# Performance work log

Measured on AMD Instinct MI355X. Metric: run time of the kernel, lower is better.

The kernel has to match this reference:

```python
"""Hybrid chunk-causal streaming-encoder block.

One pre-norm layer: parallel mLSTM (chunkwise matrix memory) and forgetting-attention
branches read the same RMS-normalised input through one combined input projection,
each branch is projected to D_MODEL, branches are merged by per-channel sigmoid gates
computed from the input, then one output projection and a residual add; then a
pre-norm SwiGLU FFN with residual add; one final RMSNorm.

Inputs: x (BATCH, SEQ, D_MODEL) float32; per-layer parameters stacked on a leading DEPTH axis.
Output: (BATCH, SEQ, D_MODEL).
"""
import jax
import jax.numpy as jnp
from jax import lax
import numpy as np

D_MODEL = 1024
BATCH = 8
SEQ = 2048
DEPTH = 1

CHUNK = 64
Q_BLOCK = 128
EPS = 1e-6
H_M = 4
W_M = D_MODEL // 2
DH_M = W_M // H_M
CONV_K = 4
H_F = 8
W_F = D_MODEL // 2
D_FF = (8 * D_MODEL + 3 * 256 - 1) // (3 * 256) * 256
IN_SIZES = (W_M, W_M, W_M, W_M, H_M, H_M, W_F, W_F, W_F, H_F, D_MODEL, D_MODEL)
N_IN = sum(IN_SIZES)
MF_OFF = 4 * W_M + H_M
FF_OFF = 4 * W_M + 2 * H_M + 3 * W_F


def rmsnorm(x, g):
    xf = x.astype(jnp.float32)
    y = xf * lax.rsqrt(jnp.mean(xf * xf, axis=-1, keepdims=True) + EPS)
    return (y * g.astype(jnp.float32)).astype(x.dtype)


def split_heads(t, n_heads):
    b, s, _ = t.shape
    return t.reshape(b, s, n_heads, -1).transpose(0, 2, 1, 3)


def merge_heads(t):
    b, h, s, d = t.shape
    return t.transpose(0, 2, 1, 3).reshape(b, s, h * d)


def causal_depthwise_conv(u, w, b):
    y = lax.conv_general_dilated(
        u, w[:, None, :].astype(u.dtype), window_strides=(1,),
        padding=[(CONV_K - 1, 0)], dimension_numbers=("NWC", "WIO", "NWC"),
        feature_group_count=u.shape[-1])
    return y + b.astype(u.dtype)


def mlstm_chunkwise(q, k, v, log_i, log_f):
    """Stabilised mLSTM, chunkwise-parallel.
    q, k, v: (B, H, S, d) float32; log_i: input-gate preactivation (i = exp(log_i));
    log_f: log sigmoid forget gate; both (B, H, S). Returns (C_t q_t) / max(|n_t.q_t|, 1)."""
    bsz, nh, s, d = q.shape
    nc = s // CHUNK

    def to_chunks(t):
        t = t.reshape(bsz, nh, nc, CHUNK, *t.shape[3:])
        return jnp.moveaxis(t, 2, 0)

    causal = jnp.tril(jnp.ones((CHUNK, CHUNK), dtype=bool))

    def step(carry, inp):
        c_mat, n_vec, m_prev = carry
        qc, kc, vc, ic, fc = inp
        b = jnp.cumsum(fc, axis=-1)
        log_d = jnp.where(causal, b[..., :, None] - b[..., None, :] + ic[..., None, :], -jnp.inf)
        m_inter = b + m_prev[..., None]
        m_t = jnp.maximum(m_inter, jnp.max(log_d, axis=-1))
        a = jnp.exp(m_inter - m_t)
        s_qk = jnp.einsum("bhtd,bhsd->bhts", qc, kc) * jnp.exp(log_d - m_t[..., None])
        num = a[..., None] * jnp.einsum("bhtk,bhkv->bhtv", qc, c_mat) + jnp.einsum("bhts,bhsv->bhtv", s_qk, vc)
        den = a * jnp.einsum("bhtk,bhk->bht", qc, n_vec) + jnp.sum(s_qk, axis=-1)
        h = num / jnp.maximum(jnp.abs(den), jnp.exp(-m_t))[..., None]
        b_last = b[..., -1]
        log_w = b_last[..., None] - b + ic
        m_new = jnp.maximum(b_last + m_prev, jnp.max(log_w, axis=-1))
        decay = jnp.exp(b_last + m_prev - m_new)
        w = jnp.exp(log_w - m_new[..., None])
        c_new = decay[..., None, None] * c_mat + jnp.einsum("bhs,bhsk,bhsv->bhkv", w, kc, vc)
        n_new = decay[..., None] * n_vec + jnp.einsum("bhs,bhsk->bhk", w, kc)
        return (c_new, n_new, m_new), h

    init = (jnp.zeros((bsz, nh, d, d), jnp.float32),
            jnp.zeros((bsz, nh, d), jnp.float32),
            jnp.zeros((bsz, nh), jnp.float32))
    _, hs = lax.scan(step, init, (to_chunks(q), to_chunks(k), to_chunks(v),
                                  to_chunks(log_i), to_chunks(log_f)))
    return jnp.moveaxis(hs, 0, 2).reshape(bsz, nh, s, d)


def forgetting_attention(q, k, v, log_f):
    """FoX: softmax attention with logit[t,s] += sum_{s<j<=t} log f_j, per-frame causal.
    q, k, v: (B, H, S, d) float32; log_f: (B, H, S). Swept in Q_BLOCK query blocks over causal key prefixes."""
    s = q.shape[2]
    scale = q.shape[-1] ** -0.5
    cum = jnp.cumsum(log_f, axis=-1)
    outs = []
    for blk in range(s // Q_BLOCK):
        lo = blk * Q_BLOCK
        hi = lo + Q_BLOCK
        logits = (jnp.einsum("bhtd,bhsd->bhts", q[:, :, lo:hi], k[:, :, :hi]) * scale
                  + (cum[:, :, lo:hi, None] - cum[:, :, None, :hi]))
        mask = (lo + jnp.arange(Q_BLOCK))[:, None] >= jnp.arange(hi)[None, :]
        p = jax.nn.softmax(jnp.where(mask, logits, -jnp.inf), axis=-1)
        outs.append(jnp.einsum("bhts,bhsd->bhtd", p, v[:, :, :hi]))
    return jnp.concatenate(outs, axis=2)


def swiglu(h, w_gate, w_up, w_down):
    return (jax.nn.silu(h @ w_gate) * (h @ w_up)) @ w_down


def setup_inputs(seed: int = 0) -> dict:
    key = jax.random.key(seed)
    ks = jax.random.split(key, 16)

    def dense(k, shape, fan_in):
        return jax.random.normal(k, shape, jnp.float32) * fan_in ** -0.5

    def gain(k, shape):
        return 1.0 + 0.02 * jax.random.normal(k, shape, jnp.float32)

    x = jax.random.normal(ks[0], (BATCH, SEQ, D_MODEL), jnp.float32)
    norm1_g = gain(ks[1], (DEPTH, D_MODEL))
    w_in = dense(ks[2], (DEPTH, D_MODEL, N_IN), D_MODEL)
    b_in = 0.02 * jax.random.normal(ks[3], (DEPTH, N_IN), jnp.float32)
    b_in = b_in.at[:, MF_OFF:MF_OFF + H_M].add(jnp.linspace(3.0, 6.0, H_M))
    b_in = b_in.at[:, FF_OFF:FF_OFF + H_F].add(jnp.linspace(2.0, 6.0, H_F))
    conv_w = dense(ks[4], (DEPTH, CONV_K, 2 * W_M), CONV_K)
    conv_b = 0.02 * jax.random.normal(ks[5], (DEPTH, 2 * W_M), jnp.float32)
    mlstm_norm_g = gain(ks[6], (DEPTH, W_M))
    w_br_mlstm = dense(ks[7], (DEPTH, W_M, D_MODEL), W_M)
    w_br_fox = dense(ks[8], (DEPTH, W_F, D_MODEL), W_F)
    w_out = dense(ks[9], (DEPTH, D_MODEL, D_MODEL), D_MODEL)
    norm2_g = gain(ks[10], (DEPTH, D_MODEL))
    w_gate = dense(ks[11], (DEPTH, D_MODEL, D_FF), D_MODEL)
    w_up = dense(ks[12], (DEPTH, D_MODEL, D_FF), D_MODEL)
    w_down = dense(ks[13], (DEPTH, D_FF, D_MODEL), D_FF)
    norm_f_g = gain(ks[14], (D_MODEL,))
    return {"x": x, "norm1_g": norm1_g, "w_in": w_in, "b_in": b_in,
            "conv_w": conv_w, "conv_b": conv_b, "mlstm_norm_g": mlstm_norm_g,
            "w_br_mlstm": w_br_mlstm, "w_br_fox": w_br_fox, "w_out": w_out,
            "norm2_g": norm2_g, "w_gate": w_gate, "w_up": w_up, "w_down": w_down,
            "norm_f_g": norm_f_g}


def reference(x, norm1_g, w_in, b_in, conv_w, conv_b, mlstm_norm_g, w_br_mlstm,
              w_br_fox, w_out, norm2_g, w_gate, w_up, w_down, norm_f_g):
    f32 = jnp.float32
    split_points = np.cumsum(IN_SIZES)[:-1].tolist()
    for l in range(DEPTH):
        h = rmsnorm(x, norm1_g[l])
        z = h @ w_in[l] + b_in[l]
        mq, mk, mv, mo, mi, mf, fq, fk, fv, ff, gm, gf = jnp.split(z, split_points, axis=-1)

        qk = jax.nn.silu(causal_depthwise_conv(jnp.concatenate([mq, mk], axis=-1), conv_w[l], conv_b[l]))
        mq, mk = qk[..., :W_M], qk[..., W_M:]
        hm = mlstm_chunkwise(
            split_heads(mq, H_M).astype(f32),
            split_heads(mk, H_M).astype(f32) * DH_M ** -0.5,
            split_heads(mv, H_M).astype(f32),
            mi.astype(f32).transpose(0, 2, 1),
            jax.nn.log_sigmoid(mf.astype(f32)).transpose(0, 2, 1))
        hm = hm * lax.rsqrt(jnp.mean(hm * hm, axis=-1, keepdims=True) + EPS)
        y_m = (merge_heads(hm) * mlstm_norm_g[l].astype(f32)
               * jax.nn.sigmoid(mo.astype(f32))).astype(x.dtype)

        hf = forgetting_attention(
            split_heads(fq, H_F).astype(f32),
            split_heads(fk, H_F).astype(f32),
            split_heads(fv, H_F).astype(f32),
            jax.nn.log_sigmoid(ff.astype(f32)).transpose(0, 2, 1))
        y_f = merge_heads(hf).astype(x.dtype)

        mix = jax.nn.sigmoid(gm) * (y_m @ w_br_mlstm[l]) + jax.nn.sigmoid(gf) * (y_f @ w_br_fox[l])
        x = x + mix @ w_out[l]

        x = x + swiglu(rmsnorm(x, norm2_g[l]), w_gate[l], w_up[l], w_down[l])
    return rmsnorm(x, norm_f_g)
```

## Files before the change

### kernel.hip

```cpp
#include <hip/hip_runtime.h>
#include <hip/hip_cooperative_groups.h>
#include <hip/hip_bf16.h>
#include <cstdio>
#include <cstdint>
#include <cmath>
namespace pg8 {
#define PG8_LAS __attribute__((address_space(3)))
typedef unsigned short bf16_t;
typedef short bf16x8 __attribute__((ext_vector_type(8)));
typedef float f32x4 __attribute__((ext_vector_type(4)));
typedef unsigned u32x4 __attribute__((ext_vector_type(4)));
constexpr int BM = 256, BK = 64, HALF = 128, HTB = HALF * BK * 2  , STAGE_BYTES = 8 * HTB, NXCD = 8, WGM = 8;

__host__ __device__ __forceinline__ int lds_byte(int r, int c) { const int st = (r >> 4) * 2 + (c >> 5), rr = r & 15, cc = c & 31, ob = rr * 64 + cc * 2; return st * 1024 + (ob ^ (((ob >> 9) & 1) << 5)); }
__host__ __device__ __forceinline__ void stage_rc(int b, int& R, int& C) { const int st = b / 1024, sb = b % 1024, swz = sb ^ (((sb >> 9) & 1) << 5); R = (st >> 1) * 16 + swz / 64; C = (st & 1) * 32 + (swz % 64) / 2; }
__host__ __device__ __forceinline__ int perm32(int rho) { const int n = rho >> 4, i = rho & 15; return 8 * (i >> 2) + 4 * n + (i & 3); }

struct Unit { int pm, pn; };
struct Gemm { const bf16_t* A; const bf16_t* Bt; int M, N, K; };

struct StaticOrder {
    int nM, nN, nwg, G, c;
    __host__ __device__ void init(int M, int N, int G_, int c_) { nM = M / BM; nN = N / BM; nwg = nM * nN; G = G_; c = c_; }
    __host__ __device__ bool next(int i, Unit& u) const {
        const long L = (long)i * G + c; if (L >= nwg) return false;
        int wgid = (int)L; { const int q = nwg / NXCD, r = nwg % NXCD, xcd = wgid % NXCD, off = wgid / NXCD; wgid = (xcd < r ? xcd * (q + 1) : r * (q + 1) + (xcd - r) * q) + off; }
        const int nig = WGM * nN, gid = wgid / nig, fm = gid * WGM, gsz = (nM - fm) < WGM ? (nM - fm) : WGM;
        u.pm = fm + ((wgid % nig) % gsz); u.pn = (wgid % nig) / gsz; return true;
    }
    __device__ __forceinline__ void a_ready(const Unit&) const {}
    __device__ __forceinline__ void done(const Unit&) const {}
};

__device__ __forceinline__ unsigned cvt_pk_bf16(float lo, float hi) { unsigned r; asm volatile("v_cvt_pk_bf16_f32 %0, %1, %2" : "=v"(r) : "v"(lo), "v"(hi)); return r; }
typedef float f32x2 __attribute__((ext_vector_type(2)));
typedef float f32x2 __attribute__((ext_vector_type(2))); typedef __bf16 bf16x2_t __attribute__((ext_vector_type(2)));
__device__ __forceinline__ unsigned pkbf(float lo, float hi) { f32x2 v = {lo, hi}; bf16x2_t b = __builtin_convertvector(v, bf16x2_t); return __builtin_bit_cast(unsigned, b); }
__device__ __forceinline__ float bflo(unsigned w) { return __uint_as_float(w << 16); }
__device__ __forceinline__ float bfhi(unsigned w) { return __uint_as_float(w & 0xffff0000u); }
__device__ __forceinline__ float sigm(float v) { return 1.0f / (1.0f + __expf(-v)); }
constexpr int ZP = 5632;
constexpr float ATT_C2 = 0.125f * 1.4426950408889634f;
constexpr float RMS_EPS = 1e-6f;
struct EpiInProj {
    static constexpr bool PERM = true, AFTER_DRAIN = false;
    bf16_t* Z; const float* rstd; const float* bias;
    __device__ __forceinline__ void operator()(const f32x4 (&acc)[2][2][4][2], const Unit& u, int wr, int wc, int fr, int fq) const {
        const int colt = u.pn * BM;
        const int srcoff = (colt >= 2048 ? 8 : 0) + (colt >= 3584 ? 8 : 0);
        const float sc = (colt >= 2048 && colt < 2560) ? ATT_C2 : 1.f;
        const int col0 = colt + wc * 32 + 8 * fq;
        f32x4 bv[2][2];
#pragma unroll
        for (int bj = 0; bj < 2; ++bj)
#pragma unroll
            for (int n = 0; n < 2; ++n) bv[bj][n] = *(const f32x4*)(bias + srcoff + col0 + bj * HALF + 4 * n);
#pragma unroll
        for (int ai = 0; ai < 2; ++ai)
#pragma unroll
            for (int m = 0; m < 4; ++m) { const int row = u.pm * BM + ai * HALF + wr * 64 + m * 16 + fr; const float rs = rstd[row]; bf16_t* rowp = Z + (size_t)row * ZP + col0;
#pragma unroll
                for (int bj = 0; bj < 2; ++bj) { const f32x4 v0 = (acc[ai][bj][m][0] * rs + bv[bj][0]) * sc, v1 = (acc[ai][bj][m][1] * rs + bv[bj][1]) * sc;
                    u32x4 w; w.x = pkbf(v0[0], v0[1]); w.y = pkbf(v0[2], v0[3]); w.z = pkbf(v1[0], v1[1]); w.w = pkbf(v1[2], v1[3]);
                    *(u32x4*)(rowp + bj * HALF) = w; } }
    }
};
template <int PASS> struct EpiBranch {
    static constexpr bool PERM = true, AFTER_DRAIN = false;
    bf16_t* mix; const bf16_t* Z;
    __device__ __forceinline__ void operator()(const f32x4 (&acc)[2][2][4][2], const Unit& u, int wr, int wc, int fr, int fq) const {
        const int col0 = u.pn * BM + wc * 32 + 8 * fq;
#pragma unroll
        for (int ai = 0; ai < 2; ++ai)
#pragma unroll
            for (int m = 0; m < 4; ++m) { const int row = u.pm * BM + ai * HALF + wr * 64 + m * 16 + fr;
                const bf16_t* gp = Z + (size_t)row * ZP + (PASS == 0 ? 3584 : 4608) + col0; bf16_t* mp = mix + (size_t)row * 1024 + col0;
#pragma unroll
                for (int bj = 0; bj < 2; ++bj) { const u32x4 g = *(const u32x4*)(gp + bj * HALF); const f32x4 a0 = acc[ai][bj][m][0], a1 = acc[ai][bj][m][1];
                    float v[8];
                    v[0] = sigm(bflo(g.x)) * a0[0]; v[1] = sigm(bfhi(g.x)) * a0[1]; v[2] = sigm(bflo(g.y)) * a0[2]; v[3] = sigm(bfhi(g.y)) * a0[3];
                    v[4] = sigm(bflo(g.z)) * a1[0]; v[5] = sigm(bfhi(g.z)) * a1[1]; v[6] = sigm(bflo(g.w)) * a1[2]; v[7] = sigm(bfhi(g.w)) * a1[3];
                    if (PASS == 1) { const u32x4 p = *(const u32x4*)(mp + bj * HALF);
                        v[0] += bflo(p.x); v[1] += bfhi(p.x); v[2] += bflo(p.y); v[3] += bfhi(p.y); v[4] += bflo(p.z); v[5] += bfhi(p.z); v[6] += bflo(p.w); v[7] += bfhi(p.w); }
                    u32x4 w; w.x = pkbf(v[0], v[1]); w.y = pkbf(v[2], v[3]); w.z = pkbf(v[4], v[5]); w.w = pkbf(v[6], v[7]);
                    *(u32x4*)(mp + bj * HALF) = w; } }
    }
};
struct EpiResid {
    static constexpr bool PERM = false, AFTER_DRAIN = false;
    const float* base; float* out; bf16_t* xb; float* rowss;
    __device__ __forceinline__ void operator()(const f32x4 (&acc)[2][2][4][2], const Unit& u, int wr, int wc, int fr, int fq) const {
        typedef unsigned u32x2v __attribute__((ext_vector_type(2)));
        const int col0 = u.pn * BM + wc * 32 + 4 * fq;
#pragma unroll
        for (int ai = 0; ai < 2; ++ai)
#pragma unroll
            for (int m = 0; m < 4; ++m) { const int row = u.pm * BM + ai * HALF + wr * 64 + m * 16 + fr; const size_t off = (size_t)row * 1024 + col0; float ss = 0.f;
#pragma unroll
                for (int bj = 0; bj < 2; ++bj)
#pragma unroll
                    for (int n = 0; n < 2; ++n) { const f32x4 o = *(const f32x4*)(base + off + bj * HALF + n * 16) + acc[ai][bj][m][n];
                        *(f32x4*)(out + off + bj * HALF + n * 16) = o; ss += (o[0] * o[0] + o[1] * o[1]) + (o[2] * o[2] + o[3] * o[3]);
                        if (xb) { u32x2v w; w.x = pkbf(o[0], o[1]); w.y = pkbf(o[2], o[3]); *(u32x2v*)(xb + off + bj * HALF + n * 16) = w; } }
                ss += __shfl_xor(ss, 16); ss += __shfl_xor(ss, 32);
                if (fq == 0) unsafeAtomicAdd(rowss + row, ss); }
    }
};
struct EpiSwiglu {
    static constexpr bool PERM = true, AFTER_DRAIN = false;
    bf16_t* H; const float* rowss;
    __device__ __forceinline__ void operator()(const f32x4 (&acc)[2][2][4][2], const Unit& u, int wr, int wc, int fr, int fq) const {
        const int col0 = u.pn * HALF + wc * 32 + 8 * fq;
#pragma unroll
        for (int ai = 0; ai < 2; ++ai)
#pragma unroll
            for (int m = 0; m < 4; ++m) { const int row = u.pm * BM + ai * HALF + wr * 64 + m * 16 + fr; const float rs = rsqrtf(rowss[row] * (1.0f / 1024.0f) + RMS_EPS);
                float v[8];
#pragma unroll
                for (int n = 0; n < 2; ++n)
#pragma unroll
                    for (int j = 0; j < 4; ++j) { const float g = acc[ai][0][m][n][j] * rs, up = acc[ai][1][m][n][j] * rs; v[4 * n + j] = g * sigm(g) * up; }
                u32x4 w; w.x = pkbf(v[0], v[1]); w.y = pkbf(v[2], v[3]); w.z = pkbf(v[4], v[5]); w.w = pkbf(v[6], v[7]);
                *(u32x4*)(H + (size_t)row * 2816 + col0) = w; }
    }
};
template <class Epi, class Sched, bool ALIGN_EPI = false, bool SP2 = false>
__device__ __forceinline__ void gemm_phase(PG8_LAS unsigned char* lds, const Gemm g, const Sched& S, const Epi& E) {
    const int tid = threadIdx.x, wid = __builtin_amdgcn_readfirstlane(tid >> 6), lane = tid & 63, wr = wid >> 2, wc = wid & 3, fr = lane & 15, fq = lane >> 4;
    const int K = g.K, nt = K / BK;
    unsigned voffA[2], voffB[2];
#pragma unroll
    for (int i = 0; i < 2; ++i) { int R, C; stage_rc(tid * 16 + i * 8192, R, C); const int Rb = Epi::PERM ? ((R & ~31) + perm32(R & 31)) : R;
        voffA[i] = (unsigned)(R * K + C) * 2u; voffB[i] = (unsigned)(Rb * K + C) * 2u; }
    const size_t kstep = (size_t)(BK * 2);
    const size_t hstep = (size_t)HALF * K * 2;
    const size_t tstep = 2 * hstep;
    const unsigned ldsw = (unsigned)wid * 1024u;
    const int aoff = lds_byte(wr * 64 + fr, fq * 8), boff = lds_byte(wc * 32 + fr, fq * 8);
#define PG8_SA(b, h) (((b) * 2 + (h)) * HTB)
#define PG8_SB(b, h) ((4 + (b) * 2 + (h)) * HTB)
#define PG8_STAGE(bufoff, gbase, voff) do { _Pragma("unroll") for (int _i = 0; _i < 2; ++_i) \
        __builtin_amdgcn_global_load_lds((const unsigned*)((const char*)(gbase) + (voff)[_i]), (PG8_LAS unsigned*)(lds + (bufoff) + ldsw + _i * 8192), 16, 0, 0); } while (0)
#define PG8_LDA(dst, b, h) do { _Pragma("unroll") for (int m = 0; m < 4; ++m) _Pragma("unroll") for (int k = 0; k < 2; ++k) dst[m][k] = *(const PG8_LAS bf16x8*)(lds + PG8_SA(b, h) + aoff + m * 2048 + k * 1024); } while (0)
#define PG8_LDB(dst, b, h) do { _Pragma("unroll") for (int n = 0; n < 2; ++n) _Pragma("unroll") for (int k = 0; k < 2; ++k) dst[n][k] = *(const PG8_LAS bf16x8*)(lds + PG8_SB(b, h) + boff + n * 2048 + k * 1024); } while (0)
#define PG8_MMA(ai, bj, At, Bt) do { __builtin_amdgcn_s_setprio(1); _Pragma("unroll") for (int m = 0; m < 4; ++m) _Pragma("unroll") for (int n = 0; n < 2; ++n) _Pragma("unroll") for (int k = 0; k < 2; ++k) \
        acc[ai][bj][m][n] = __builtin_amdgcn_mfma_f32_16x16x32_bf16(Bt[n][k], At[m][k], acc[ai][bj][m][n], 0, 0, 0); __builtin_amdgcn_s_setprio(0); } while (0)
#define PG8_WAIT_V(n) asm volatile("s_waitcnt vmcnt(" #n ")" ::: "memory")
#define PG8_WAIT_L(n) asm volatile("s_waitcnt lgkmcnt(" #n ")" ::: "memory")
#define PG8_BAR __builtin_amdgcn_s_barrier()
#define PG8_SCHED __builtin_amdgcn_sched_barrier(0)
    Unit cur, nxt; int ui = 0;
    if (!S.next(0, cur)) return;
    f32x4 acc[2][2][4][2];
#pragma unroll
    for (int a = 0; a < 2; ++a)
#pragma unroll
        for (int b = 0; b < 2; ++b)
#pragma unroll
            for (int m = 0; m < 4; ++m)
#pragma unroll
                for (int n = 0; n < 2; ++n) acc[a][b][m][n] = (f32x4){0.f, 0.f, 0.f, 0.f};
    bf16x8 At[4][2], B0[2][2], B1[2][2];
    const char* cA = (const char*)g.A + (size_t)cur.pm * tstep; const char* cB = (const char*)g.Bt + (size_t)cur.pn * tstep;
    S.a_ready(cur);
    if constexpr (SP2) {
        PG8_STAGE(PG8_SB(0, 0), cB, voffB); PG8_STAGE(PG8_SB(0, 1), cB + hstep, voffB); PG8_STAGE(PG8_SA(0, 0), cA, voffA); PG8_STAGE(PG8_SA(0, 1), cA + hstep, voffA);
        if (wr == 1) PG8_BAR;
        PG8_WAIT_V(2); PG8_BAR;
        PG8_STAGE(PG8_SB(1, 0), cB + kstep, voffB); PG8_STAGE(PG8_SA(1, 0), cA + kstep, voffA); PG8_STAGE(PG8_SB(1, 1), cB + hstep + kstep, voffB);
        PG8_WAIT_V(6); PG8_BAR;
    } else {
        PG8_STAGE(PG8_SB(0, 0), cB, voffB); PG8_STAGE(PG8_SA(0, 0), cA, voffA); PG8_STAGE(PG8_SB(0, 1), cB + hstep, voffB); PG8_STAGE(PG8_SA(0, 1), cA + hstep, voffA);
        if (wr == 1) PG8_BAR;
        PG8_WAIT_V(4); PG8_BAR;
        PG8_STAGE(PG8_SB(1, 0), cB + kstep, voffB); PG8_STAGE(PG8_SA(1, 0), cA + kstep, voffA); PG8_STAGE(PG8_SB(1, 1), cB + hstep + kstep, voffB);
        PG8_WAIT_V(6); PG8_BAR;
    }
    for (;;) {
        const bool has_next = S.next(ui + 1, nxt);
        const char* nA = has_next ? (const char*)g.A + (size_t)nxt.pm * tstep : cA; const char* nB = has_next ? (const char*)g.Bt + (size_t)nxt.pn * tstep : cB;
        for (int t = 0; t < nt; t += 2) {
            const bool last = (t == nt - 2);
            const char* a1 = cA + (size_t)(t + 1) * kstep;
            const char* a2 = last ? nA : cA + (size_t)(t + 2) * kstep; const char* b2 = last ? nB : cB + (size_t)(t + 2) * kstep;
            const char* a3 = a2 + kstep; const char* b3 = b2 + kstep;
            if (last && has_next) S.a_ready(nxt);
            if constexpr (SP2) {
            PG8_LDB(B0, 0, 0); PG8_LDB(B1, 0, 1); PG8_SCHED; PG8_LDA(At, 0, 0); PG8_STAGE(PG8_SA(1, 1), a1 + hstep, voffA);
            PG8_WAIT_V(8); PG8_WAIT_L(0); PG8_BAR; PG8_MMA(0, 0, At, B0); PG8_MMA(0, 1, At, B1); PG8_BAR; PG8_SCHED;
            PG8_LDA(At, 0, 1); PG8_STAGE(PG8_SB(0, 0), b2, voffB); PG8_STAGE(PG8_SB(0, 1), b2 + hstep, voffB); PG8_STAGE(PG8_SA(0, 0), a2, voffA);
            PG8_WAIT_V(8); PG8_WAIT_L(0); PG8_BAR; PG8_MMA(1, 0, At, B0); PG8_MMA(1, 1, At, B1); PG8_BAR; PG8_SCHED;
            PG8_LDB(B0, 1, 0); PG8_LDB(B1, 1, 1); PG8_SCHED; PG8_LDA(At, 1, 0); PG8_STAGE(PG8_SA(0, 1), a2 + hstep, voffA);
            PG8_WAIT_V(8); PG8_WAIT_L(0); PG8_BAR; PG8_MMA(0, 0, At, B0); PG8_MMA(0, 1, At, B1); PG8_BAR; PG8_SCHED;
            PG8_LDA(At, 1, 1); PG8_STAGE(PG8_SB(1, 0), b3, voffB); PG8_STAGE(PG8_SB(1, 1), b3 + hstep, voffB); PG8_STAGE(PG8_SA(1, 0), a3, voffA);
            PG8_WAIT_V(8); PG8_WAIT_L(0); PG8_BAR; PG8_MMA(1, 0, At, B0); PG8_MMA(1, 1, At, B1); PG8_BAR; PG8_SCHED;
            } else {
            PG8_LDB(B0, 0, 0); PG8_SCHED; PG8_LDA(At, 0, 0); PG8_STAGE(PG8_SA(1, 1), a1 + hstep, voffA);
            PG8_WAIT_L(8); PG8_BAR; PG8_WAIT_L(0); PG8_MMA(0, 0, At, B0); PG8_BAR; PG8_SCHED;
            PG8_LDB(B1, 0, 1); PG8_STAGE(PG8_SB(0, 0), b2, voffB);
            PG8_BAR; PG8_WAIT_L(0); PG8_MMA(0, 1, At, B1); PG8_BAR;
            PG8_LDA(At, 0, 1); PG8_STAGE(PG8_SA(0, 0), a2, voffA);
            PG8_BAR; PG8_WAIT_L(0); PG8_MMA(1, 0, At, B0); PG8_BAR; PG8_SCHED;
            PG8_STAGE(PG8_SB(0, 1), b2 + hstep, voffB);
            PG8_WAIT_V(6); PG8_BAR; PG8_MMA(1, 1, At, B1); PG8_BAR;
            PG8_LDB(B0, 1, 0); PG8_SCHED; PG8_LDA(At, 1, 0); PG8_STAGE(PG8_SA(0, 1), a2 + hstep, voffA);
            PG8_WAIT_L(8); PG8_BAR; PG8_WAIT_L(0); PG8_MMA(0, 0, At, B0); PG8_BAR; PG8_SCHED;
            PG8_LDB(B1, 1, 1); PG8_STAGE(PG8_SB(1, 0), b3, voffB);
            PG8_BAR; PG8_WAIT_L(0); PG8_MMA(0, 1, At, B1); PG8_BAR;
            PG8_LDA(At, 1, 1); PG8_STAGE(PG8_SA(1, 0), a3, voffA);
            PG8_BAR; PG8_WAIT_L(0); PG8_MMA(1, 0, At, B0); PG8_BAR; PG8_SCHED;
            PG8_STAGE(PG8_SB(1, 1), b3 + hstep, voffB);
            PG8_WAIT_V(6); PG8_BAR; PG8_MMA(1, 1, At, B1); PG8_BAR;
            }
        }
        if constexpr (ALIGN_EPI) { if (wr == 0) PG8_BAR; }
        if constexpr (!Epi::AFTER_DRAIN) { E(acc, cur, wr, wc, fr, fq); S.done(cur); }
        if (!has_next) break;
#pragma unroll
        for (int a = 0; a < 2; ++a)
#pragma unroll
            for (int b = 0; b < 2; ++b)
#pragma unroll
                for (int m = 0; m < 4; ++m)
#pragma unroll
                    for (int n = 0; n < 2; ++n) acc[a][b][m][n] = (f32x4){0.f, 0.f, 0.f, 0.f};
        cur = nxt; cA = nA; cB = nB; ++ui;
        if constexpr (ALIGN_EPI) { if (wr == 1) PG8_BAR; }
    }
    PG8_WAIT_V(0);
    if constexpr (!ALIGN_EPI) { if (wr == 0) PG8_BAR; }
    PG8_BAR;
    if constexpr (Epi::AFTER_DRAIN) { E.fused(acc, cur, wr, wc, fr, fq, lds, wid, lane); S.done(cur); }
#undef PG8_SA
#undef PG8_SB
#undef PG8_STAGE
#undef PG8_LDA
#undef PG8_LDB
#undef PG8_MMA
#undef PG8_WAIT_V
#undef PG8_WAIT_L
#undef PG8_BAR
#undef PG8_SCHED
}
}
namespace attn_body {
using bf16=__hip_bfloat16;
using bf16x8=__attribute__((ext_vector_type(8)))short;
using s16x4=__attribute__((ext_vector_type(4)))short;
using f32x16=__attribute__((ext_vector_type(16)))float;
using u32x4=__attribute__((ext_vector_type(4)))unsigned;
constexpr int BATCH=8,NHEAD=8,SEQ=2048,D=64,QP=5632,OP=512;
constexpr int NW=8,QBLK=32,QB=QBLK*NW,KVBLK=64,NQB=SEQ/QB;
constexpr int ATTN_UNIT_ROWS=QB;
__device__ __forceinline__ int crow(int r,int hi){return (r&3)+8*(r>>2)+4*hi;}
#define SBAR() __builtin_amdgcn_sched_barrier(0)
__device__ __forceinline__ void cmask(f32x16&p0,f32x16&p1,int jb,int qrel,int hi){
  const float NEG=-INFINITY; int kb=64*jb+4*hi;
  #pragma unroll
  for(int r=0;r<16;++r){int kv=kb+(r&3)+8*(r>>2); if(kv>qrel)p0[r]=NEG; if(kv+32>qrel)p1[r]=NEG;}
}

constexpr int NSLOT=3, SLOTB=8192;
constexpr int LDS_K=0, LDS_V=NSLOT*SLOTB, LDS_WS=2*NSLOT*SLOTB, LDS_OST=LDS_WS+NW*64*4, LDS_KB=LDS_OST+NW*4096, LDS_BYTES=LDS_KB+SEQ*4;
constexpr float C2=0.125f*1.4426950408889634f;
__device__ __forceinline__ void glds16(const void*gsrc,unsigned lds_dst){unsigned keep;
  asm volatile("s_mov_b32 %0, m0\n\ts_mov_b32 m0, %2\n\ts_nop 0\n\tglobal_load_lds_dwordx4 %1, off\n\ts_mov_b32 m0, %0":"=&s"(keep):"v"(gsrc),"s"(lds_dst):"memory");}
__device__ __forceinline__ float max3f(float a,float b,float c){float r;asm("v_max3_f32 %0, %1, %2, %3":"=v"(r):"v"(a),"v"(b),"v"(c));return r;}
__device__ __forceinline__ float max2f(float a,float b){float r;asm("v_max_f32_e32 %0, %1, %2":"=v"(r):"v"(a),"v"(b));return r;}
__device__ __forceinline__ float fadd_s(float a,float b){float r;asm("v_add_f32_e32 %0, %1, %2":"=v"(r):"v"(a),"v"(b));return r;}
__device__ __forceinline__ float fsub_s(float a,float b){float r;asm("v_sub_f32_e32 %0, %1, %2":"=v"(r):"v"(a),"v"(b));return r;}
typedef float f32x2_t __attribute__((ext_vector_type(2))); typedef __bf16 bf16x2_t __attribute__((ext_vector_type(2)));
__device__ __forceinline__ unsigned cvtpk_s(float lo,float hi){f32x2_t v={lo,hi};bf16x2_t b=__builtin_convertvector(v,bf16x2_t);return __builtin_bit_cast(unsigned,b);}
#define WAIT_BAR(N) asm volatile("s_waitcnt vmcnt(" #N ") lgkmcnt(0)\n\ts_barrier":::"memory")

__device__ __forceinline__ void qkt(f32x16&p0,f32x16&p1,const char*Kslot,const bf16x8*qr,const f32x16&i0,const f32x16&i1,int r32,int hi){
  const char*kb=Kslot+hi*1024+r32*16;
  #pragma unroll
  for(int d0=0;d0<4;++d0){
    const bf16x8 b0=*reinterpret_cast<const bf16x8*>(kb+d0*2048);
    const bf16x8 b1=*reinterpret_cast<const bf16x8*>(kb+d0*2048+512);
    if(d0==0){p0=__builtin_amdgcn_mfma_f32_32x32x16_bf16(b0,qr[0],i0,0,0,0);p1=__builtin_amdgcn_mfma_f32_32x32x16_bf16(b1,qr[0],i1,0,0,0);}
    else{p0=__builtin_amdgcn_mfma_f32_32x32x16_bf16(b0,qr[d0],p0,0,0,0);p1=__builtin_amdgcn_mfma_f32_32x32x16_bf16(b1,qr[d0],p1,0,0,0);}}
}
typedef __attribute__((address_space(3))) const char* lds_cptr;
typedef short v4i16_t __attribute__((ext_vector_type(4)));
__device__ __forceinline__ void kload8(bf16x8*kf,lds_cptr kp){
  kf[0]=*(const __attribute__((address_space(3))) bf16x8*)(kp);      kf[1]=*(const __attribute__((address_space(3))) bf16x8*)(kp+512);
  kf[2]=*(const __attribute__((address_space(3))) bf16x8*)(kp+2048); kf[3]=*(const __attribute__((address_space(3))) bf16x8*)(kp+2560);
  kf[4]=*(const __attribute__((address_space(3))) bf16x8*)(kp+4096); kf[5]=*(const __attribute__((address_space(3))) bf16x8*)(kp+4608);
  kf[6]=*(const __attribute__((address_space(3))) bf16x8*)(kp+6144); kf[7]=*(const __attribute__((address_space(3))) bf16x8*)(kp+6656);
}
__device__ __forceinline__ void kload2(bf16x8*kf,lds_cptr kp,int j){ kf[2*j]=*(const __attribute__((address_space(3))) bf16x8*)(kp+j*2048); kf[2*j+1]=*(const __attribute__((address_space(3))) bf16x8*)(kp+j*2048+512); }
__device__ __forceinline__ s16x4 vtr(lds_cptr p){ return __builtin_bit_cast(s16x4,__builtin_amdgcn_ds_read_tr16_b64_v4i16((__attribute__((address_space(3))) v4i16_t*)p)); }
__device__ __forceinline__ float rowmax(const f32x16&p0,const f32x16&p1){
  float a=max3f(p0[0],p0[1],p1[0]),b=max3f(p0[2],p0[3],p1[1]);a=max3f(a,p1[2],p1[3]);
  #pragma unroll
  for(int r=4;r<16;r+=4){a=max3f(a,p0[r],p0[r+1]);b=max3f(b,p0[r+2],p0[r+3]);a=max3f(a,p1[r],p1[r+1]);b=max3f(b,p1[r+2],p1[r+3]);}
  const float m=max2f(a,b);
  auto rr=__builtin_amdgcn_permlane32_swap(__float_as_uint(m),__float_as_uint(m),false,false);
  return max2f(__uint_as_float(rr[0]),__uint_as_float(rr[1]));
}
__device__ __forceinline__ void pv(f32x16*o,int vb,bf16x8 pa0,bf16x8 pa1,bf16x8 pa2,bf16x8 pa3){
  #pragma unroll
  for(int d0=0;d0<2;++d0){s16x4 lo[4],hi[4];
    #pragma unroll
    for(int ks=0;ks<4;++ks){
      asm volatile("ds_read_b64_tr_b16 %0,%1 offset:%c2":"=&v"(lo[ks]):"v"(vb),"i"(d0*4096+ks*1024):"memory");
      asm volatile("ds_read_b64_tr_b16 %0,%1 offset:%c2":"=&v"(hi[ks]):"v"(vb),"i"(d0*4096+ks*1024+512):"memory");}
    asm volatile("s_waitcnt lgkmcnt(0)":::"memory");SBAR();
    #define PK(k) (bf16x8){lo[k][0],lo[k][1],lo[k][2],lo[k][3],hi[k][0],hi[k][1],hi[k][2],hi[k][3]}
    o[d0]=__builtin_amdgcn_mfma_f32_32x32x16_bf16(pa0,PK(0),o[d0],0,0,0);
    o[d0]=__builtin_amdgcn_mfma_f32_32x32x16_bf16(pa1,PK(1),o[d0],0,0,0);
    o[d0]=__builtin_amdgcn_mfma_f32_32x32x16_bf16(pa2,PK(2),o[d0],0,0,0);
    o[d0]=__builtin_amdgcn_mfma_f32_32x32x16_bf16(pa3,PK(3),o[d0],0,0,0);
    #undef PK
  }
}

#ifndef ATTN_STORE16
#define ATTN_STORE16(p,v) (*(u32x4*)(p)=(v))
#endif
template<int THRL> __device__ __forceinline__ void attn_unit(int b,int h,int qb,const bf16*Q,const bf16*__restrict__ K,const bf16*__restrict__ V,bf16*O,const float*__restrict__ cum,char*shm){
  const int tid=threadIdx.x,lane=tid&63,r32=lane&31,hi=lane>>5; const int wid=__builtin_amdgcn_readfirstlane(tid>>6);
  const long rowbase=(long)b*SEQ; const int q0=qb*QB;
  {
    __attribute__((address_space(3))) float* kbw=(__attribute__((address_space(3))) float*)((__attribute__((address_space(3))) char*)shm+LDS_KB);
    const float cref=cum[q0];
    for(int i=tid;i<q0+QB;i+=NW*64) kbw[i]=(cref-cum[i])*1.4426950408889634f; }
  const bf16*Qw=Q+(rowbase+q0+wid*QBLK)*QP+h*D;
  const bf16*Kh=K+rowbase*QP+h*D,*Vh=V+rowbase*QP+h*D;
  const unsigned lds0=(unsigned)(uintptr_t)shm;
  float*wsf=(float*)(shm+LDS_WS)+wid*64;
  const bf16*ksrc=Kh+(long)lane*QP+wid*8;
  const bf16*vsrc=Vh+(long)(16*(wid&3)+(lane>>2))*QP+(wid>>2)*32+(lane&3)*8;
  const unsigned kdst=lds0+LDS_K+wid*1024, vdst=lds0+LDS_V+wid*1024;
  #define DMA_K(t,slot) glds16(ksrc+(long)(t)*KVBLK*QP,(unsigned)__builtin_amdgcn_readfirstlane(kdst+(slot)))
  #define DMA_V(t,slot) glds16(vsrc+(long)(t)*KVBLK*QP,(unsigned)__builtin_amdgcn_readfirstlane(vdst+(slot)))
  const int vb0=(int)(lds0+LDS_V)+((lane>>4)&1)*32+(lane&3)*8+(4*hi+((lane&15)>>2))*64;
  const char*Kbase=shm+LDS_K; bf16x8 kf[8];
  const lds_cptr shm3=(lds_cptr)shm; const lds_cptr kp0=shm3+LDS_K+hi*1024+r32*16; const lds_cptr vp0=shm3+LDS_V+((lane>>4)&1)*32+(lane&3)*8+(4*hi+((lane&15)>>2))*64;
  const int NT=(q0+QB)/KVBLK;
  DMA_K(0,0);DMA_V(0,0);DMA_K(1,SLOTB);
  bf16x8 qr[4];
  #pragma unroll
  for(int d0=0;d0<4;++d0)qr[d0]=*reinterpret_cast<const bf16x8*>(&Qw[(long)r32*QP+d0*16+hi*8]);
  float mhat=0.f,l_reg=0.f;f32x16 o[2];o[0]=f32x16{};o[1]=f32x16{};
  const int qrel=wid*QBLK+r32;
  #define CMASK(P0,P1,t) do{int jb_=(t)-(NT-4); if(jb_>=0)cmask(P0,P1,jb_,qrel,hi);}while(0)
  typedef float kbf4 __attribute__((ext_vector_type(4)));
  const __attribute__((address_space(3))) float* kbr=(const __attribute__((address_space(3))) float*)(shm3+LDS_KB)+4*hi;
  #define INITB1(P0,t,OFF) do{ const __attribute__((address_space(3))) float* kb_=kbr+64*(t)+(OFF); \
    _Pragma("unroll") for(int g_=0;g_<4;++g_){ const kbf4 b0_=*(const __attribute__((address_space(3))) kbf4*)(kb_+8*g_); \
      P0[4*g_]=b0_.x-mhat; P0[4*g_+1]=b0_.y-mhat; P0[4*g_+2]=b0_.z-mhat; P0[4*g_+3]=b0_.w-mhat; } }while(0)
  #define INITB(P0,P1,t) do{ INITB1(P0,t,0); INITB1(P1,t,32); }while(0)
  bool resc=false;
  #define START(P0,P1) do{ const float rm=rowmax(P0,P1); resc=false; \
    { const float dl=rm; mhat=fadd_s(mhat,dl); \
      _Pragma("unroll") for(int r=0;r<16;++r){P0[r]=fsub_s(P0[r],dl);P1[r]=fsub_s(P1[r],dl);} \
      } \
    _Pragma("unroll") for(int r=0;r<16;++r)P0[r]=__builtin_amdgcn_exp2f(P0[r]); }while(0)
  #define RESC() do{ if(resc){ asm volatile("s_waitcnt lgkmcnt(0)":::"memory"); \
      _Pragma("unroll") for(int d_=0;d_<2;++d_) _Pragma("unroll") for(int r=0;r<16;++r)o[d_][r]*=wsf[crow(r,hi)]; } }while(0)
  f32x16 pA0,pA1,pB0,pB1;
  int sl_prev=0,sl_cur=0,sl_next=SLOTB;
  #define ROT() do{sl_prev=sl_cur;sl_cur=sl_next;sl_next=(sl_next==(NSLOT-1)*SLOTB)?0:sl_next+SLOTB;}while(0)
  DMA_K(2,2*SLOTB);
  WAIT_BAR(3);
  INITB(pA0,pA1,0); qkt(pA0,pA1,Kbase,qr,pA0,pA1,r32,hi);asm volatile("s_nop 15\n\ts_nop 7":"+v"(pA0),"+v"(pA1));CMASK(pA0,pA1,0);
  START(pA0,pA1);
  _Pragma("unroll") for(int r=0;r<16;++r)pA1[r]=__builtin_amdgcn_exp2f(pA1[r]);
  WAIT_BAR(0);
  DMA_K(3,0);DMA_V(1,SLOTB);
  ROT();
  kload8(kf,kp0+sl_cur);
  WAIT_BAR(2);
  s16x4 vlo[8],vhi[8]; u32x4 pw0,pw1,pw2,pw3;
  #define PKW(P,B) cvtpk_s(P[B],P[B+1])
  #define PAF(k) __builtin_bit_cast(bf16x8,pw##k)
  #define VFR(i) (bf16x8){vlo[i][0],vlo[i][1],vlo[i][2],vlo[i][3],vhi[i][0],vhi[i][1],vhi[i][2],vhi[i][3]}
  #define PIN(x) asm volatile("":"+v"(x))
  #define MX3(a,b,c) __builtin_fmaxf(__builtin_fmaxf((a),(b)),(c))
  #define GAPA(MF,A0,A1,A2,A3,W0,W1,PW) do{ MF; sacc+=A0; sacc+=A1; sacc+=A2; sacc+=A3; PIN(sacc); W0; W1; PIN(PW); SBAR(); }while(0)
  #define EX(v) __builtin_amdgcn_exp2f(v)
  #define GAPB(MF,X,B) do{ MF; X[B]=EX(X[B]); X[B+1]=EX(X[B+1]); X[B+2]=EX(X[B+2]); X[B+3]=EX(X[B+3]); PIN(X); SBAR(); }while(0)
  #define VRD(i) do{ vlo[i]=vtr(vp_+(((i)>>2)*4096+((i)&3)*1024)); vhi[i]=vtr(vp_+(((i)>>2)*4096+((i)&3)*1024+512)); }while(0)
  #define KRD(G,j) do{ if(G){ kload2(kf,kp0+sl_next,j); SBAR(); } }while(0)
  #define STEP(C0,C1,P0,P1,t,GK,GV,GL) do{ SBAR(); INITB1(C0,t,0); SBAR(); \
    const lds_cptr vp_=vp0+sl_prev; \
    VRD(0); SBAR(); float sacc=(P0[0]+P0[1]); \
    GAPA(C0=__builtin_amdgcn_mfma_f32_32x32x16_bf16(kf[0],qr[0],C0,0,0,0), P0[2],P0[3],P0[4],P0[5],     pw0[0]=PKW(P0,0), pw0[1]=PKW(P0,2), pw0); \
    VRD(4); INITB1(C1,t,32); SBAR(); GAPA(C1=__builtin_amdgcn_mfma_f32_32x32x16_bf16(kf[1],qr[0],C1,0,0,0), P0[6],P0[7],P0[8],P0[9],     pw0[2]=PKW(P0,4), pw0[3]=PKW(P0,6), pw0); \
    VRD(1); SBAR(); GAPA(C0=__builtin_amdgcn_mfma_f32_32x32x16_bf16(kf[2],qr[1],C0,0,0,0),   P0[10],P0[11],P0[12],P0[13], pw1[0]=PKW(P0,8), pw1[1]=PKW(P0,10), pw1); \
    VRD(5); SBAR(); GAPA(C1=__builtin_amdgcn_mfma_f32_32x32x16_bf16(kf[3],qr[1],C1,0,0,0),   P0[14],P0[15],P1[0],P1[1],   pw1[2]=PKW(P0,12),pw1[3]=PKW(P0,14), pw1); \
    VRD(2); SBAR(); GAPA(C0=__builtin_amdgcn_mfma_f32_32x32x16_bf16(kf[4],qr[2],C0,0,0,0),   P1[2],P1[3],P1[4],P1[5],     pw2[0]=PKW(P1,0), pw2[1]=PKW(P1,2), pw2); \
    VRD(6); SBAR(); GAPA(C1=__builtin_amdgcn_mfma_f32_32x32x16_bf16(kf[5],qr[2],C1,0,0,0),   P1[6],P1[7],P1[8],P1[9],     pw2[2]=PKW(P1,4), pw2[3]=PKW(P1,6), pw2); \
    VRD(3); SBAR(); GAPA(C0=__builtin_amdgcn_mfma_f32_32x32x16_bf16(kf[6],qr[3],C0,0,0,0),   P1[10],P1[11],P1[12],P1[13], pw3[0]=PKW(P1,8), pw3[1]=PKW(P1,10), pw3); \
    VRD(7); SBAR(); GAPA(C1=__builtin_amdgcn_mfma_f32_32x32x16_bf16(kf[7],qr[3],C1,0,0,0),   P1[14],P1[15],0.f,0.f,       pw3[2]=PKW(P1,12),pw3[3]=PKW(P1,14), pw3); \
    l_reg+=sacc; \
    if(GK){DMA_K((t)+3,sl_cur);} if(GV){DMA_V((t)+1,sl_next);} \
    CMASK(C0,C1,t); \
    { float a=MX3(C0[0],C0[1],C1[0]),b=MX3(C0[2],C0[3],C1[1]); a=MX3(a,C1[2],C1[3]); \
      _Pragma("unroll") for(int r=4;r<16;r+=4){a=MX3(a,C0[r],C0[r+1]);b=MX3(b,C0[r+2],C0[r+3]);a=MX3(a,C1[r],C1[r+1]);b=MX3(b,C1[r+2],C1[r+3]);} \
      float rm=__builtin_fmaxf(a,b); { auto rr=__builtin_amdgcn_permlane32_swap(__float_as_uint(rm),__float_as_uint(rm),false,false); rm=__builtin_fmaxf(__uint_as_float(rr[0]),__uint_as_float(rr[1])); } \
      resc=false; \
      if(__builtin_expect(__any(rm>(float)THRL),0)){ const float dl=__builtin_fmaxf(rm,0.f); mhat+=dl; \
        _Pragma("unroll") for(int r=0;r<16;++r){C0[r]-=dl;C1[r]-=dl;} \
        const float f=__builtin_amdgcn_exp2f(-dl); l_reg*=f; if(hi==0)wsf[r32]=f; resc=true; } } \
    SBAR(); \
    GAPB(o[0]=__builtin_amdgcn_mfma_f32_32x32x16_bf16(PAF(0),VFR(0),o[0],0,0,0), C0,0); \
    GAPB(o[1]=__builtin_amdgcn_mfma_f32_32x32x16_bf16(PAF(0),VFR(4),o[1],0,0,0), C0,4); \
    KRD(GL,0); GAPB(o[0]=__builtin_amdgcn_mfma_f32_32x32x16_bf16(PAF(1),VFR(1),o[0],0,0,0), C0,8); \
    KRD(GL,1); GAPB(o[1]=__builtin_amdgcn_mfma_f32_32x32x16_bf16(PAF(1),VFR(5),o[1],0,0,0), C0,12); \
    KRD(GL,2); GAPB(o[0]=__builtin_amdgcn_mfma_f32_32x32x16_bf16(PAF(2),VFR(2),o[0],0,0,0), C1,0); \
    KRD(GL,3); GAPB(o[1]=__builtin_amdgcn_mfma_f32_32x32x16_bf16(PAF(2),VFR(6),o[1],0,0,0), C1,4); \
    GAPB(o[0]=__builtin_amdgcn_mfma_f32_32x32x16_bf16(PAF(3),VFR(3),o[0],0,0,0), C1,8); \
    GAPB(o[1]=__builtin_amdgcn_mfma_f32_32x32x16_bf16(PAF(3),VFR(7),o[1],0,0,0), C1,12); \
    }while(0)
  int t=1;
  #undef CMASK
  #define CMASK(P0,P1,t) do{}while(0)
  for(;t+5<NT;t+=2){
    STEP(pB0,pB1,pA0,pA1,t,true,true,true);     WAIT_BAR(2); RESC(); ROT();
    STEP(pA0,pA1,pB0,pB1,t+1,true,true,true);   WAIT_BAR(2); RESC(); ROT();
  }
  #undef CMASK
  #define CMASK(P0,P1,t) do{int jb_=(t)-(NT-4); if(jb_>=0)cmask(P0,P1,jb_,qrel,hi);}while(0)
  #define ENDW(tt) do{ if((tt)+3<NT){WAIT_BAR(2);} else if((tt)+2<NT){WAIT_BAR(1);} else {WAIT_BAR(0);} }while(0)
  for(;t+1<NT;t+=2){
    STEP(pB0,pB1,pA0,pA1,t,(t+3<NT),(t+1<NT),(t+1<NT));       ENDW(t);   RESC(); ROT();
    STEP(pA0,pA1,pB0,pB1,t+1,(t+4<NT),(t+2<NT),(t+2<NT));     ENDW(t+1); RESC(); ROT();
  }
  STEP(pB0,pB1,pA0,pA1,NT-1,false,false,false); RESC();
  { float sacc=pB0[0]+pB0[1]; _Pragma("unroll") for(int r=2;r<16;++r)sacc+=pB0[r]; _Pragma("unroll") for(int r=0;r<16;++r)sacc+=pB1[r]; l_reg+=sacc;
    pw0=(u32x4){PKW(pB0,0),PKW(pB0,2),PKW(pB0,4),PKW(pB0,6)};pw1=(u32x4){PKW(pB0,8),PKW(pB0,10),PKW(pB0,12),PKW(pB0,14)};pw2=(u32x4){PKW(pB1,0),PKW(pB1,2),PKW(pB1,4),PKW(pB1,6)};pw3=(u32x4){PKW(pB1,8),PKW(pB1,10),PKW(pB1,12),PKW(pB1,14)};
    SBAR(); pv(o,vb0+sl_cur,PAF(0),PAF(1),PAF(2),PAF(3)); }
  #undef PKW
  #undef PAF
  #undef VFR
  #undef PIN
  #undef MX3
  #undef GAPA
  #undef GAPB
  #undef EX
  #undef VRD
  #undef KRD
  #undef STEP
  #undef ENDW
  {auto rr=__builtin_amdgcn_permlane32_swap(__float_as_uint(l_reg),__float_as_uint(l_reg),false,false);l_reg=__uint_as_float(rr[0])+__uint_as_float(rr[1]);}
  if(hi==0)wsf[32+r32]=l_reg;asm volatile("s_waitcnt lgkmcnt(0)":::"memory");
  float rli[16];
  #pragma unroll
  for(int r=0;r<16;++r)rli[r]=__builtin_amdgcn_rcpf(wsf[32+crow(r,hi)]);
  bf16*Ow=O+(rowbase+q0+wid*QBLK)*OP+h*D;
  { bf16*stg=(bf16*)(shm+LDS_OST)+wid*2048;
    #pragma unroll
    for(int r=0;r<16;++r){const int orow=crow(r,hi);
      #pragma unroll
      for(int d0=0;d0<2;++d0)stg[orow*64+d0*32+r32]=__float2bfloat16(o[d0][r]*rli[r]);}
    asm volatile("s_waitcnt lgkmcnt(0)":::"memory");
    #pragma unroll
    for(int i=0;i<4;++i){const int row=i*8+(lane>>3),ch=lane&7; const u32x4 v=*(const u32x4*)(stg+row*64+ch*8); ATTN_STORE16(Ow+(long)row*OP+ch*8,v);} }
  asm volatile("s_waitcnt lgkmcnt(0)\n\ts_barrier":::"memory");
  #undef DMA_K
  #undef DMA_V
  #undef CMASK
  #undef INITB
  #undef INITB1
  #undef START
  #undef RESC
  #undef ROT
}
constexpr int ATTN_LDS_BYTES=LDS_BYTES;
struct AttnTensors { const bf16* Q; const bf16* K; const bf16* V; bf16* O; const float* cum; };
struct AttnUnit { int bh; int qb; };
struct StaticOrder {
  int vcu;
  __device__ __forceinline__ explicit StaticOrder(int vcu_):vcu(vcu_){}
  __device__ __forceinline__ bool next(int i,AttnUnit&u)const{ if(i>=2||vcu>=256)return false; const int s=vcu&3; u.bh=vcu>>2; u.qb=(i==0)?7-s:s; return true; }
  __device__ __forceinline__ void a_ready(const AttnUnit&)const{}
  __device__ __forceinline__ void done(const AttnUnit&)const{}
};
template<class Sched,int THRL=8> __device__ __forceinline__ void attn_phase(char*lds,const AttnTensors&T,const Sched&S){
  AttnUnit u;
  for(int i=0;S.next(i,u);++i){ S.a_ready(u); attn_unit<THRL>(u.bh/NHEAD,u.bh%NHEAD,u.qb,T.Q,T.K,T.V,T.O,T.cum+(long)u.bh*SEQ,lds); S.done(u); }
}
#undef SBAR
#undef WAIT_BAR
}
namespace cg = cooperative_groups;
#define LAS __attribute__((address_space(3)))
typedef unsigned short bf16_t;
typedef unsigned v4u __attribute__((ext_vector_type(4)));
typedef unsigned v2u __attribute__((ext_vector_type(2)));
typedef float f32x4 __attribute__((ext_vector_type(4)));
typedef short bf16x8 __attribute__((ext_vector_type(8)));
using pg8::pkbf; using pg8::bflo; using pg8::bfhi; using pg8::sigm;
constexpr int NWAVES = 8, NTHR = 512;
constexpr int T = 16384, DMODEL = 1024, SEQ = 2048, NB = 8, ZP = 5632, NIN = 5648, DFF = 2816;
constexpr float EPS = 1e-6f;
constexpr size_t MiB = 1u << 20;
constexpr size_t WS_RSTD1 = 64 * 1024, WS_RSS2 = 128 * 1024, WS_RSS3 = 192 * 1024, WS_MPREV = 256 * 1024;
constexpr size_t WS_GATES = 1 * MiB;
constexpr size_t WS_CUMF = 2 * MiB;
constexpr size_t WS_NPREV = 2 * MiB + 512 * 1024;
constexpr size_t WS_WIN = 3 * MiB, WS_WGU = 14 * MiB, WS_WD = 25 * MiB, WS_WBM = 31 * MiB, WS_WBF = 32 * MiB, WS_WOUT = 33 * MiB;
constexpr size_t WS_XB = 35 * MiB;
constexpr size_t WS_Z = 67 * MiB;
constexpr size_t WS_H = WS_Z;
constexpr size_t WS_X1B = WS_Z + 88 * MiB;
constexpr size_t WS_END = WS_Z + 176 * MiB;
constexpr size_t OUT_YM = 0, OUT_YF = 16 * MiB, OUT_CST = 32 * MiB;

constexpr int LDS_BYTES = 147456;
constexpr int MISC_OFF = 131072 + 320;
#define GAS __attribute__((address_space(1)))

struct Args { const float* in[15]; float* out; unsigned char* ws; int ph_lo, ph_hi; };

__device__ __forceinline__ float logsig(float v) { return fminf(v, 0.f) - log1pf(expf(-fabsf(v))); }
__device__ __forceinline__ float silu(float v) { return v / (1.0f + __expf(-v)); }

__device__ __forceinline__ void p0_transpose_item(const float* __restrict__ W, int ldw, int K, bf16_t* WT, int dest_row0, int src_col0, const float* __restrict__ kscale, LAS float* scr, int kb, int lane) {
    const int k0 = 64 * kb;
#pragma unroll 8
    for (int i = 0; i < 32; ++i) { const int kk = 2 * i + (lane >> 5); const float sc = kscale ? kscale[k0 + kk] : 1.f; scr[kk * 33 + (lane & 31)] = W[(size_t)(k0 + kk) * ldw + src_col0 + (lane & 31)] * sc; }
    asm volatile("s_waitcnt lgkmcnt(0)" ::: "memory");
    const int c = lane & 7;
#pragma unroll
    for (int j = 0; j < 4; ++j) { const int n = (lane >> 3) + 8 * j; const LAS float* s = scr + (8 * c) * 33 + n;
        v4u o; o.x = pkbf(s[0 * 33], s[1 * 33]); o.y = pkbf(s[2 * 33], s[3 * 33]); o.z = pkbf(s[4 * 33], s[5 * 33]); o.w = pkbf(s[6 * 33], s[7 * 33]);
        *(v4u*)(WT + (size_t)(dest_row0 + n) * K + k0 + 8 * c) = o; }
    asm volatile("s_waitcnt lgkmcnt(0)" ::: "memory");
}
__device__ __forceinline__ void p0_row_group(const float* __restrict__ x, const float* __restrict__ g1, const float* __restrict__ w_in, const float* __restrict__ b_in,
                                             bf16_t* xb, float* rstd1, float* gates, int grp, int lane) {
    const int m = lane & 15, kq = lane >> 4, row0 = 16 * grp;
    const float* xr = x + (size_t)(row0 + m) * DMODEL + 8 * kq;
    bf16_t* xo = xb + (size_t)(row0 + m) * DMODEL + 8 * kq;
    const int gsrc = (m < 8) ? 2048 + m : 3584 + m;
    const float* wp = w_in + gsrc + (size_t)(8 * kq) * NIN;
    const float* gp = g1 + 8 * kq;
    f32x4 acc = {0.f, 0.f, 0.f, 0.f}; float ss = 0.f;
#pragma unroll 2
    for (int it = 0; it < 32; ++it) {
        const f32x4 a0 = *(const f32x4*)(xr + 32 * it), a1 = *(const f32x4*)(xr + 32 * it + 4);
        const f32x4 s0 = *(const f32x4*)(gp + 32 * it), s1 = *(const f32x4*)(gp + 32 * it + 4);
        float bw[8];
#pragma unroll
        for (int i = 0; i < 8; ++i) bw[i] = wp[(size_t)(32 * it + i) * NIN];
        ss += (a0[0] * a0[0] + a0[1] * a0[1]) + (a0[2] * a0[2] + a0[3] * a0[3]) + (a1[0] * a1[0] + a1[1] * a1[1]) + (a1[2] * a1[2] + a1[3] * a1[3]);
        v4u o; o.x = pkbf(a0[0], a0[1]); o.y = pkbf(a0[2], a0[3]); o.z = pkbf(a1[0], a1[1]); o.w = pkbf(a1[2], a1[3]);
        *(v4u*)(xo + 32 * it) = o;
#pragma unroll
        for (int i = 0; i < 4; ++i) acc = __builtin_amdgcn_mfma_f32_16x16x4f32(a0[i], bw[i] * s0[i], acc, 0, 0, 0);
#pragma unroll
        for (int i = 0; i < 4; ++i) acc = __builtin_amdgcn_mfma_f32_16x16x4f32(a1[i], bw[4 + i] * s1[i], acc, 0, 0, 0);
    }
    ss += __shfl_xor(ss, 16); ss += __shfl_xor(ss, 32);
    const float rstd = rsqrtf(ss * (1.0f / DMODEL) + EPS);
    if (kq == 0) rstd1[row0 + m] = rstd;
    const float bias = b_in[(m < 8) ? 2048 + m : 3584 + m];
#pragma unroll
    for (int r = 0; r < 4; ++r) { const int rr = 4 * kq + r; const float rs = __shfl(rstd, rr); float v = acc[r] * rs + bias; if (m >= 4) v = logsig(v); gates[(size_t)(row0 + rr) * 16 + m] = v; }
}
__device__ __forceinline__ void fox_cumsum(const float* __restrict__ gates, float* cumf, int bh, int lane) {
    const int b = bh >> 3, h = bh & 7; const float* gp = gates + ((size_t)b * SEQ + 32 * lane) * 16 + 8 + h;
    float tot = 0.f;
#pragma unroll 8
    for (int j = 0; j < 32; ++j) tot += gp[j * 16];
    float incl = tot;
#pragma unroll
    for (int o = 1; o < 64; o <<= 1) { const float t = __shfl_up(incl, o); if (lane >= o) incl += t; }
    float run = incl - tot; float* cp = cumf + (size_t)bh * SEQ + 32 * lane;
#pragma unroll 8
    for (int j = 0; j < 32; ++j) { run += gp[j * 16]; cp[j] = run; }
}
__device__ __forceinline__ void conv8(const bf16_t* zrow, int tpos, const float* __restrict__ cw, const float* __restrict__ cb, int ch0, float (&o)[8]) {
    const f32x4 b0 = *(const f32x4*)(cb + ch0), b1 = *(const f32x4*)(cb + ch0 + 4);
    o[0] = b0[0]; o[1] = b0[1]; o[2] = b0[2]; o[3] = b0[3]; o[4] = b1[0]; o[5] = b1[1]; o[6] = b1[2]; o[7] = b1[3];
#pragma unroll
    for (int j = 0; j < 4; ++j) { const int tt = tpos - 3 + j;
        if (tt >= 0) { const v4u r = *(const v4u*)(zrow + (long)(j - 3) * ZP); const f32x4 w0 = *(const f32x4*)(cw + j * 1024 + ch0), w1 = *(const f32x4*)(cw + j * 1024 + ch0 + 4);
            o[0] += w0[0] * bflo(r.x); o[1] += w0[1] * bfhi(r.x); o[2] += w0[2] * bflo(r.y); o[3] += w0[3] * bfhi(r.y);
            o[4] += w1[0] * bflo(r.z); o[5] += w1[1] * bfhi(r.z); o[6] += w1[2] * bflo(r.w); o[7] += w1[3] * bfhi(r.w); } }
#pragma unroll
    for (int i = 0; i < 8; ++i) o[i] = silu(o[i]);
}
__device__ __forceinline__ void chunk_gates(const float* __restrict__ gates, int b, int h, int c, int lane, float& bcum, float& g) {
    const float* gp = gates + ((size_t)b * SEQ + c * 64 + lane) * 16;
    const float ic = gp[h], fc = gp[4 + h];
    float incl = fc;
#pragma unroll
    for (int o = 1; o < 64; o <<= 1) { const float t = __shfl_up(incl, o); if (lane >= o) incl += t; }
    bcum = incl; g = ic - incl;
}
__device__ __forceinline__ float wave_max(float v) {
#pragma unroll
    for (int o = 1; o < 64; o <<= 1) v = fmaxf(v, __shfl_xor(v, o));
    return v;
}
constexpr int MS_KT = 0, MS_KT_BYTES = 16 * 72 * 2, MS_VT = 2 * MS_KT_BYTES, MS_VT_BYTES = 128 * 72 * 2;
__device__ __forceinline__ void mlstm_state_item(LAS unsigned char* lds, const bf16_t* __restrict__ Z, const float* __restrict__ gates, const float* __restrict__ conv_w, const float* __restrict__ conv_b,
                                                 bf16_t* CstT, float* nprev, float* mprev, int bh, int slice) {
    const int tid = threadIdx.x, lane = tid & 63, wave = __builtin_amdgcn_readfirstlane(tid >> 6);
    const int b = bh >> 2, h = bh & 3;
    const int vs = tid >> 3, vpart = tid & 7;
    const int ks = tid >> 1, kdp = tid & 1;
    const int kch = 512 + h * 128 + slice * 16 + 8 * kdp;
    const bf16_t* vsrc = Z + ((size_t)b * SEQ + vs) * ZP + 1024 + h * 128 + 16 * vpart;
    const bf16_t* ksrc = Z + ((size_t)b * SEQ + ks) * ZP + kch;
    f32x4 acc = {0.f, 0.f, 0.f, 0.f}; float nst = 0.f, m_prev = 0.f;
    for (int c = 0; c < 32; ++c) {
        const int buf = c & 1;
        LAS bf16_t* kT = (LAS bf16_t*)(lds + MS_KT + buf * MS_KT_BYTES); LAS bf16_t* vT = (LAS bf16_t*)(lds + MS_VT + buf * MS_VT_BYTES);
        float bcum, g; chunk_gates(gates, b, h, c, lane, bcum, g);
        const float M63 = fmaxf(m_prev, wave_max(g)); const float w = expf(g - M63), decay = expf(m_prev - M63), blast = __shfl(bcum, 63);
        { const int dv = 16 * wave + (lane & 15), dk0 = slice * 16 + 4 * (lane >> 4);
          v2u o; o.x = pkbf(acc[0], acc[1]); o.y = pkbf(acc[2], acc[3]);
          *(v2u*)(CstT + ((size_t)(bh * 32 + c) * 128 + dv) * 128 + dk0) = o;
          if (wave == 0 && lane < 16) nprev[(size_t)(bh * 32 + c) * 128 + slice * 16 + lane] = nst;
          if (slice == 0 && tid == 0) mprev[bh * 32 + c] = m_prev; }
        { const v4u r0 = *(const v4u*)(vsrc + (size_t)c * 64 * ZP), r1 = *(const v4u*)(vsrc + (size_t)c * 64 * ZP + 8);
          LAS bf16_t* d = vT + (16 * vpart) * 72 + vs;
          d[0 * 72] = (bf16_t)(r0.x & 0xffff); d[1 * 72] = (bf16_t)(r0.x >> 16); d[2 * 72] = (bf16_t)(r0.y & 0xffff); d[3 * 72] = (bf16_t)(r0.y >> 16);
          d[4 * 72] = (bf16_t)(r0.z & 0xffff); d[5 * 72] = (bf16_t)(r0.z >> 16); d[6 * 72] = (bf16_t)(r0.w & 0xffff); d[7 * 72] = (bf16_t)(r0.w >> 16);
          d[8 * 72] = (bf16_t)(r1.x & 0xffff); d[9 * 72] = (bf16_t)(r1.x >> 16); d[10 * 72] = (bf16_t)(r1.y & 0xffff); d[11 * 72] = (bf16_t)(r1.y >> 16);
          d[12 * 72] = (bf16_t)(r1.z & 0xffff); d[13 * 72] = (bf16_t)(r1.z >> 16); d[14 * 72] = (bf16_t)(r1.w & 0xffff); d[15 * 72] = (bf16_t)(r1.w >> 16); }
        { const float ws = __shfl(w, (wave & 1) * 32 + (lane >> 1)) * 0.08838834764831845f;
          if (tid < 128) { float kv[8]; conv8(ksrc + (size_t)c * 64 * ZP, c * 64 + ks, conv_w, conv_b, kch, kv);
            LAS bf16_t* d = kT + (8 * kdp) * 72 + ks;
#pragma unroll
            for (int i = 0; i < 8; i += 2) { const unsigned p = pkbf(kv[i] * ws, kv[i + 1] * ws); d[i * 72] = (bf16_t)(p & 0xffff); d[(i + 1) * 72] = (bf16_t)(p >> 16); } } }
        __syncthreads();
        { const bf16x8 a0 = *(const LAS bf16x8*)(kT + (lane & 15) * 72 + 8 * (lane >> 4)), a1 = *(const LAS bf16x8*)(kT + (lane & 15) * 72 + 32 + 8 * (lane >> 4));
          const bf16x8 b0 = *(const LAS bf16x8*)(vT + (16 * wave + (lane & 15)) * 72 + 8 * (lane >> 4)), b1 = *(const LAS bf16x8*)(vT + (16 * wave + (lane & 15)) * 72 + 32 + 8 * (lane >> 4));
          acc = acc * decay;
          acc = __builtin_amdgcn_mfma_f32_16x16x32_bf16(a0, b0, acc, 0, 0, 0);
          acc = __builtin_amdgcn_mfma_f32_16x16x32_bf16(a1, b1, acc, 0, 0, 0);
          float ps = 0.f;
#pragma unroll
          for (int i = 0; i < 8; ++i) ps += __uint_as_float((unsigned)(unsigned short)a0[i] << 16) + __uint_as_float((unsigned)(unsigned short)a1[i] << 16);
          ps += __shfl_xor(ps, 16); ps += __shfl_xor(ps, 32);
          nst = decay * nst + ps; }
        m_prev = blast + M63;
    }
    __syncthreads();
}
constexpr int MO_QS = 0, MO_KS = 64 * 136 * 2, MO_VT = 2 * 64 * 136 * 2, MO_SP = MO_VT + 128 * 72 * 2, MO_TAB = MO_SP + 64 * 72 * 2;
__device__ __forceinline__ void mlstm_out_item(LAS unsigned char* lds, const bf16_t* __restrict__ Z, const float* __restrict__ gates, const float* __restrict__ conv_w, const float* __restrict__ conv_b,
                                               const float* __restrict__ gnorm, const bf16_t* __restrict__ CstT, const float* __restrict__ nprev, const float* __restrict__ mprev, bf16_t* ym, int bh, int c) {
    const int tid = threadIdx.x, lane = tid & 63, wave = __builtin_amdgcn_readfirstlane(tid >> 6);
    const int b = bh >> 2, h = bh & 3, chunk = bh * 32 + c;
    LAS bf16_t* qs = (LAS bf16_t*)(lds + MO_QS); LAS bf16_t* ksm = (LAS bf16_t*)(lds + MO_KS); LAS bf16_t* vT = (LAS bf16_t*)(lds + MO_VT); LAS bf16_t* Sp = (LAS bf16_t*)(lds + MO_SP);
    LAS float* gT = (LAS float*)(lds + MO_TAB); LAS float* MT = gT + 64; LAS float* aT = gT + 128; LAS float* emT = gT + 192; LAS float* denT = gT + 256; LAS float* ssqT = gT + 320;
    const float m_prev = mprev[chunk];
    const int s = tid >> 3, part = tid & 7; const size_t zrow = ((size_t)b * SEQ + c * 64 + s) * ZP;
#pragma unroll
    for (int hh = 0; hh < 2; ++hh) { float o[8]; const int ch = h * 128 + 16 * part + 8 * hh;
        conv8(Z + zrow + ch, c * 64 + s, conv_w, conv_b, ch, o);
        v4u w; w.x = pkbf(o[0], o[1]); w.y = pkbf(o[2], o[3]); w.z = pkbf(o[4], o[5]); w.w = pkbf(o[6], o[7]); *(LAS v4u*)(qs + s * 136 + 16 * part + 8 * hh) = w;
        conv8(Z + zrow + 512 + ch, c * 64 + s, conv_w, conv_b, 512 + ch, o);
        const float sc = 0.08838834764831845f;
        w.x = pkbf(o[0] * sc, o[1] * sc); w.y = pkbf(o[2] * sc, o[3] * sc); w.z = pkbf(o[4] * sc, o[5] * sc); w.w = pkbf(o[6] * sc, o[7] * sc); *(LAS v4u*)(ksm + s * 136 + 16 * part + 8 * hh) = w; }
    { const bf16_t* vsrc = Z + zrow + 1024 + h * 128 + 16 * part; const v4u r0 = *(const v4u*)vsrc, r1 = *(const v4u*)(vsrc + 8);
      LAS bf16_t* d = vT + (16 * part) * 72 + s;
      d[0 * 72] = (bf16_t)(r0.x & 0xffff); d[1 * 72] = (bf16_t)(r0.x >> 16); d[2 * 72] = (bf16_t)(r0.y & 0xffff); d[3 * 72] = (bf16_t)(r0.y >> 16);
      d[4 * 72] = (bf16_t)(r0.z & 0xffff); d[5 * 72] = (bf16_t)(r0.z >> 16); d[6 * 72] = (bf16_t)(r0.w & 0xffff); d[7 * 72] = (bf16_t)(r0.w >> 16);
      d[8 * 72] = (bf16_t)(r1.x & 0xffff); d[9 * 72] = (bf16_t)(r1.x >> 16); d[10 * 72] = (bf16_t)(r1.y & 0xffff); d[11 * 72] = (bf16_t)(r1.y >> 16);
      d[12 * 72] = (bf16_t)(r1.z & 0xffff); d[13 * 72] = (bf16_t)(r1.z >> 16); d[14 * 72] = (bf16_t)(r1.w & 0xffff); d[15 * 72] = (bf16_t)(r1.w >> 16); }
    if (wave == 0) { float bcum, g; chunk_gates(gates, b, h, c, lane, bcum, g);
        float pm = g;
#pragma unroll
        for (int o = 1; o < 64; o <<= 1) { const float t = __shfl_up(pm, o); if (lane >= o) pm = fmaxf(pm, t); }
        const float Mt = fmaxf(m_prev, pm);
        gT[lane] = g; MT[lane] = Mt; aT[lane] = expf(m_prev - Mt); emT[lane] = expf(-(bcum + Mt)); }
    bf16x8 cf[4];
    { const bf16_t* cp = CstT + ((size_t)chunk * 128 + 16 * wave + (lane & 15)) * 128 + 8 * (lane >> 4);
#pragma unroll
      for (int k = 0; k < 4; ++k) cf[k] = *(const bf16x8*)(cp + 32 * k); }
    __syncthreads();
    { const int mt = wave >> 1;
#pragma unroll
      for (int j = 0; j < 2; ++j) { const int nt = 2 * (wave & 1) + j; f32x4 sa = {0.f, 0.f, 0.f, 0.f};
#pragma unroll
        for (int k = 0; k < 4; ++k) { const bf16x8 a = *(const LAS bf16x8*)(qs + (16 * mt + (lane & 15)) * 136 + 32 * k + 8 * (lane >> 4)), bb = *(const LAS bf16x8*)(ksm + (16 * nt + (lane & 15)) * 136 + 32 * k + 8 * (lane >> 4));
            sa = __builtin_amdgcn_mfma_f32_16x16x32_bf16(a, bb, sa, 0, 0, 0); }
        const int sc = 16 * nt + (lane & 15); const float gs = gT[sc];
#pragma unroll
        for (int i = 0; i < 4; ++i) { const int tr = 16 * mt + 4 * (lane >> 4) + i; const float v = (sc <= tr) ? sa[i] * expf(gs - MT[tr]) : 0.f;
            Sp[tr * 72 + sc] = (bf16_t)(pkbf(v, 0.f) & 0xffff); } } }
    __syncthreads();
    { const v4u r = *(const LAS v4u*)(Sp + s * 72 + 8 * part);
      float ds = (bflo(r.x) + bfhi(r.x)) + (bflo(r.y) + bfhi(r.y)) + (bflo(r.z) + bfhi(r.z)) + (bflo(r.w) + bfhi(r.w));
      const float* np = nprev + (size_t)chunk * 128 + 16 * part; float qn = 0.f;
#pragma unroll
      for (int hh = 0; hh < 2; ++hh) { const v4u q = *(const LAS v4u*)(qs + s * 136 + 16 * part + 8 * hh); const f32x4 n0 = *(const f32x4*)(np + 8 * hh), n1 = *(const f32x4*)(np + 8 * hh + 4);
          qn += bflo(q.x) * n0[0] + bfhi(q.x) * n0[1] + bflo(q.y) * n0[2] + bfhi(q.y) * n0[3] + bflo(q.z) * n1[0] + bfhi(q.z) * n1[1] + bflo(q.w) * n1[2] + bfhi(q.w) * n1[3]; }
      ds += __shfl_xor(ds, 1); ds += __shfl_xor(ds, 2); ds += __shfl_xor(ds, 4);
      qn += __shfl_xor(qn, 1); qn += __shfl_xor(qn, 2); qn += __shfl_xor(qn, 4);
      if (part == 0) denT[s] = fmaxf(fabsf(aT[s] * qn + ds), emT[s]); }
    f32x4 num[4];
#pragma unroll
    for (int mt = 0; mt < 4; ++mt) { f32x4 a4 = {0.f, 0.f, 0.f, 0.f};
#pragma unroll
        for (int k = 0; k < 4; ++k) { const bf16x8 a = *(const LAS bf16x8*)(qs + (16 * mt + (lane & 15)) * 136 + 32 * k + 8 * (lane >> 4)); a4 = __builtin_amdgcn_mfma_f32_16x16x32_bf16(a, cf[k], a4, 0, 0, 0); }
#pragma unroll
        for (int i = 0; i < 4; ++i) a4[i] *= aT[16 * mt + 4 * (lane >> 4) + i];
#pragma unroll
        for (int k = 0; k < 2; ++k) { const bf16x8 a = *(const LAS bf16x8*)(Sp + (16 * mt + (lane & 15)) * 72 + 32 * k + 8 * (lane >> 4)), bb = *(const LAS bf16x8*)(vT + (16 * wave + (lane & 15)) * 72 + 32 * k + 8 * (lane >> 4));
            a4 = __builtin_amdgcn_mfma_f32_16x16x32_bf16(a, bb, a4, 0, 0, 0); }
        num[mt] = a4; }
    __syncthreads();
#pragma unroll
    for (int mt = 0; mt < 4; ++mt)
#pragma unroll
        for (int i = 0; i < 4; ++i) { const int tr = 16 * mt + 4 * (lane >> 4) + i; const float hv = num[mt][i] / denT[tr]; num[mt][i] = hv;
            float q = hv * hv; q += __shfl_xor(q, 1); q += __shfl_xor(q, 2); q += __shfl_xor(q, 4); q += __shfl_xor(q, 8);
            if ((lane & 15) == 0) ssqT[wave * 64 + tr] = q; }
    __syncthreads();
    { const int dv = h * 128 + 16 * wave + (lane & 15); const float gn = gnorm[dv];
#pragma unroll
      for (int mt = 0; mt < 4; ++mt)
#pragma unroll
        for (int i = 0; i < 4; ++i) { const int tr = 16 * mt + 4 * (lane >> 4) + i; float tot = 0.f;
#pragma unroll
            for (int w8 = 0; w8 < 8; ++w8) tot += ssqT[w8 * 64 + tr];
            const size_t row = (size_t)b * SEQ + c * 64 + tr; const float mo = __uint_as_float((unsigned)Z[row * ZP + 1536 + dv] << 16);
            const float y = num[mt][i] * rsqrtf(tot * (1.0f / 128.0f) + EPS) * gn * sigm(mo);
            ym[row * 512 + dv] = (bf16_t)(pkbf(y, 0.f) & 0xffff); } }
}
#define XB_TMO      128
#define XB_XCNT(j)  (256  + 64 * (j))
#define XB_XSUB(j)  (1280 + 64 * (j))
#define XB_XGEN(j)  (2304 + 64 * (j))
#define XB_TOP      3328
#define XB_TOPGEN   3392
#define XCD_BAR_WORDS 3456
#define XB_SPIN_CAP (1u << 18)

__device__ __forceinline__ unsigned xb_ld(unsigned* p)              { return __hip_atomic_load(p, __ATOMIC_RELAXED, __HIP_MEMORY_SCOPE_AGENT); }
__device__ __forceinline__ unsigned xb_add(unsigned* p, unsigned v) { return __hip_atomic_fetch_add(p, v, __ATOMIC_RELAXED, __HIP_MEMORY_SCOPE_AGENT); }
__device__ __forceinline__ unsigned xb_xcc_id() { return (unsigned)__builtin_amdgcn_s_getreg((3 << 11) | 20) & 0xFu; }
#define XB_SPIN(cond, bar) do { unsigned _sp = 0; while (cond) { __builtin_amdgcn_s_sleep(1); \
    if ((++_sp & 255u) == 0u) { if (xb_ld(&(bar)[XB_TMO])) break; if (_sp > XB_SPIN_CAP) { atomicAdd(&(bar)[XB_TMO], 1u); break; } } } } while (0)

struct XcdBarrier {
    unsigned* bar; unsigned x;
    volatile LAS unsigned* st;
};

__device__ __forceinline__ XcdBarrier xcd_barrier_post(unsigned* bar, volatile LAS unsigned* st) {
    XcdBarrier b; b.bar = bar; b.x = xb_xcc_id(); b.st = st;
    if (threadIdx.x == 0) (void)xb_add(&bar[XB_XCNT(b.x)], 1u);
    return b;
}
__device__ __forceinline__ void xcd_barrier_complete(unsigned* bar, unsigned x, unsigned& nloc, unsigned& nx) {
    const unsigned G = gridDim.x * gridDim.y * gridDim.z;
    unsigned sum, cnt, mine, sp = 0u;
    for (;;) {
        sum = 0u; cnt = 0u; mine = 0u;
#pragma unroll
        for (unsigned j = 0; j < 16; ++j) { const unsigned c = xb_ld(&bar[XB_XCNT(j)]); sum += c; cnt += (c > 0u) ? 1u : 0u; mine = (j == x) ? c : mine; }
        if (sum == G) break;
        __builtin_amdgcn_s_sleep(1);
        if ((++sp & 255u) == 0u) { if (xb_ld(&bar[XB_TMO])) break; if (sp > XB_SPIN_CAP) { atomicAdd(&bar[XB_TMO], 1u); break; } }
    }
    nloc = mine > 0u ? mine : 1u; nx = cnt > 0u ? cnt : 1u;
}

__device__ __forceinline__ void xcd_barrier(const XcdBarrier& b) {
    asm volatile("s_waitcnt vmcnt(0)" ::: "memory");
    __syncthreads();
    if (threadIdx.x == 0) {
        unsigned* bar = b.bar;
        __builtin_amdgcn_s_waitcnt(0);
        unsigned nloc = b.st[0], nx = b.st[1];
        if (nloc == 0u) { xcd_barrier_complete(bar, b.x, nloc, nx); b.st[0] = nloc; b.st[1] = nx; }
        const unsigned old = xb_add(&bar[XB_XSUB(b.x)], 1u);
        const unsigned gen = old / nloc;
        if (old + 1u == (gen + 1u) * nloc) {
            __builtin_amdgcn_fence(__ATOMIC_RELEASE, "agent");
            asm volatile("s_waitcnt vmcnt(0)" ::: "memory");
            const unsigned og = xb_add(&bar[XB_TOP], 1u);
            const unsigned tg = og / nx;
            if (og + 1u == (tg + 1u) * nx) xb_add(&bar[XB_TOPGEN], 1u);
            else XB_SPIN(xb_ld(&bar[XB_TOPGEN]) == tg, bar);
            __builtin_amdgcn_fence(__ATOMIC_ACQUIRE, "agent");
            xb_add(&bar[XB_XGEN(b.x)], 1u);
            asm volatile("s_waitcnt vmcnt(0)" ::: "memory");
        } else {
            XB_SPIN(xb_ld(&bar[XB_XGEN(b.x)]) == gen, bar);
            __builtin_amdgcn_fence(__ATOMIC_ACQUIRE, "agent");
            asm volatile("s_waitcnt vmcnt(0)" ::: "memory");
        }
    }
    __syncthreads();
}
__global__ void __launch_bounds__(NTHR, 2) fwd_mega(Args args) {
    extern __shared__ __attribute__((aligned(16))) unsigned char lds_raw[];
    LAS unsigned char* lds = (LAS unsigned char*)lds_raw;
    cg::grid_group grid = cg::this_grid();
    const int tid = threadIdx.x, lane = tid & 63, wave = __builtin_amdgcn_readfirstlane(tid >> 6);
    const int G = gridDim.x, bx = blockIdx.x;
    const int vcu = (G % 8 == 0) ? (bx % 8) * (G / 8) + bx / 8 : bx;
    const int gw = vcu * NWAVES + wave, NGW = G * NWAVES;
    unsigned char* ws = args.ws;
    const float* x = args.in[0]; const float* norm1_g = args.in[1]; const float* w_in = args.in[2]; const float* b_in = args.in[3];
    const float* conv_w = args.in[4]; const float* conv_b = args.in[5]; const float* mnorm_g = args.in[6]; const float* w_brm = args.in[7]; const float* w_brf = args.in[8];
    const float* w_out = args.in[9]; const float* norm2_g = args.in[10]; const float* w_gate = args.in[11]; const float* w_up = args.in[12]; const float* w_down = args.in[13]; const float* normf_g = args.in[14];
    float* out = args.out;
    float* rstd1 = (float*)(ws + WS_RSTD1); float* rss2 = (float*)(ws + WS_RSS2); float* rss3 = (float*)(ws + WS_RSS3); float* mprev = (float*)(ws + WS_MPREV);
    float* gates = (float*)(ws + WS_GATES); float* cumf = (float*)(ws + WS_CUMF); float* nprev = (float*)(ws + WS_NPREV);
    bf16_t* WinT = (bf16_t*)(ws + WS_WIN); bf16_t* WguT = (bf16_t*)(ws + WS_WGU); bf16_t* WdT = (bf16_t*)(ws + WS_WD); bf16_t* WbmT = (bf16_t*)(ws + WS_WBM); bf16_t* WbfT = (bf16_t*)(ws + WS_WBF); bf16_t* WoutT = (bf16_t*)(ws + WS_WOUT);
    bf16_t* XB = (bf16_t*)(ws + WS_XB); bf16_t* MIX = XB; bf16_t* Z = (bf16_t*)(ws + WS_Z); bf16_t* HB = (bf16_t*)(ws + WS_H); bf16_t* X1B = (bf16_t*)(ws + WS_X1B);
    bf16_t* YM = (bf16_t*)((unsigned char*)out + OUT_YM); bf16_t* YF = (bf16_t*)((unsigned char*)out + OUT_YF); bf16_t* CstT = (bf16_t*)((unsigned char*)out + OUT_CST);
    const int lo = args.ph_lo, hi = args.ph_hi;
#define IN(k) (lo <= (k) && (k) < hi)
#define SEAM(k) do { if (IN(k) && IN((k) + 1)) xcd_barrier(bar); } while (0)
    if (tid < 32) ((LAS unsigned*)(lds + MISC_OFF))[tid] = 0u;
    __syncthreads();
    XcdBarrier bar = xcd_barrier_post((unsigned*)ws, (volatile LAS unsigned*)(lds + MISC_OFF) + 8);
    if (hi - lo > 1) grid.sync();

    if (IN(0)) {
        for (int i = bx * NTHR + tid; i < T; i += G * NTHR) { rss2[i] = 0.f; rss3[i] = 0.f; }
        if (wave < 4) { for (int grp = vcu * 4 + wave; grp < T / 16; grp += G * 4) p0_row_group(x, norm1_g, w_in, b_in, XB, rstd1, gates, grp, lane); }
        LAS float* scr = (LAS float*)(lds + wave * 16384);
        constexpr int I_IN = 16 * 176, I_GU = 16 * 176, I_D = 44 * 32, I_BM = 8 * 32, I_BF = 8 * 32, I_O = 16 * 32;
        constexpr int NITEMS = I_IN + I_GU + I_D + I_BM + I_BF + I_O;
        for (int it = gw; it < NITEMS; it += NGW) {
            int r = it;
            if (r < I_IN) { const int kb = r / 176, nb = r % 176, d0 = 32 * nb; const int s0 = d0 + (d0 >= 2048 ? 8 : 0) + (d0 >= 3584 ? 8 : 0);
                p0_transpose_item(w_in, NIN, 1024, WinT, d0, s0, norm1_g, scr, kb, lane); continue; } r -= I_IN;
            if (r < I_GU) { const int kb = r / 176, nb = r % 176, d0 = 32 * nb; const int tile = d0 >> 8, within = d0 & 255; const int j0 = tile * 128 + (within & 127);
                p0_transpose_item((within < 128) ? w_gate : w_up, DFF, 1024, WguT, d0, j0, norm2_g, scr, kb, lane); continue; } r -= I_GU;
            if (r < I_D) { const int kb = r / 32, nb = r % 32; p0_transpose_item(w_down, 1024, DFF, WdT, 32 * nb, 32 * nb, nullptr, scr, kb, lane); continue; } r -= I_D;
            if (r < I_BM) { const int kb = r / 32, nb = r % 32; p0_transpose_item(w_brm, 1024, 512, WbmT, 32 * nb, 32 * nb, nullptr, scr, kb, lane); continue; } r -= I_BM;
            if (r < I_BF) { const int kb = r / 32, nb = r % 32; p0_transpose_item(w_brf, 1024, 512, WbfT, 32 * nb, 32 * nb, nullptr, scr, kb, lane); continue; } r -= I_BF;
            { const int kb = r / 32, nb = r % 32; p0_transpose_item(w_out, 1024, 1024, WoutT, 32 * nb, 32 * nb, nullptr, scr, kb, lane); }
        }
    }
    SEAM(0);
    if (IN(1)) {
        if (wave == 0 && vcu < 64) fox_cumsum(gates, cumf, vcu, lane);
        pg8::Gemm g{XB, WinT, T, ZP, 1024}; pg8::StaticOrder S; S.init(T, ZP, G, bx);
        pg8::EpiInProj E{Z, rstd1, b_in};
        pg8::gemm_phase<pg8::EpiInProj, pg8::StaticOrder, true, true>(lds, g, S, E);
    }
    SEAM(1);
    if (IN(2)) {
        const attn_body::AttnTensors AT{(const attn_body::bf16*)(Z + 2048), (const attn_body::bf16*)(Z + 2560), (const attn_body::bf16*)(Z + 3072), (attn_body::bf16*)YF, cumf};
        const attn_body::StaticOrder S(vcu);
        attn_body::attn_phase<attn_body::StaticOrder>((char*)lds_raw, AT, S);
        __syncthreads();
        for (int it = vcu; it < 256; it += G) mlstm_state_item(lds, Z, gates, conv_w, conv_b, CstT, nprev, mprev, it >> 3, it & 7);
    }
    SEAM(2);
    if (IN(3)) {
        for (int it = vcu * 4; it < 1024; it += G * 4)
            for (int j = 0; j < 4; ++j) mlstm_out_item(lds, Z, gates, conv_w, conv_b, mnorm_g, CstT, nprev, mprev, YM, (it + j) >> 5, (it + j) & 31);
        __syncthreads();
    }
    SEAM(3);
    if (IN(4)) {
        pg8::StaticOrder S; S.init(T, 1024, G, bx);
        { pg8::Gemm g{YM, WbmT, T, 1024, 512}; pg8::EpiBranch<0> E{MIX, Z}; pg8::gemm_phase<pg8::EpiBranch<0>, pg8::StaticOrder, true, true>(lds, g, S, E); }
        { pg8::Gemm g{YF, WbfT, T, 1024, 512}; pg8::EpiBranch<1> E{MIX, Z}; pg8::gemm_phase<pg8::EpiBranch<1>, pg8::StaticOrder, true, true>(lds, g, S, E); }
    }
    SEAM(4);
    if (IN(5)) {
        pg8::Gemm g{MIX, WoutT, T, 1024, 1024}; pg8::StaticOrder S; S.init(T, 1024, G, bx);
        pg8::EpiResid E{x, out, X1B, rss2};
        pg8::gemm_phase<pg8::EpiResid, pg8::StaticOrder, true, true>(lds, g, S, E);
    }
    SEAM(5);
    if (IN(6)) {
        pg8::Gemm g{X1B, WguT, T, 2 * DFF, 1024}; pg8::StaticOrder S; S.init(T, 2 * DFF, G, bx);
        pg8::EpiSwiglu E{HB, rss2};
        pg8::gemm_phase<pg8::EpiSwiglu, pg8::StaticOrder, true, true>(lds, g, S, E);
    }
    SEAM(6);
    if (IN(7)) {
        pg8::Gemm g{HB, WdT, T, 1024, DFF}; pg8::StaticOrder S; S.init(T, 1024, G, bx);
        pg8::EpiResid E{out, out, nullptr, rss3};
        pg8::gemm_phase<pg8::EpiResid, pg8::StaticOrder, true, true>(lds, g, S, E);
    }
    SEAM(7);
    if (IN(8)) {
        f32x4 gv[4];
#pragma unroll
        for (int j = 0; j < 4; ++j) gv[j] = *(const f32x4*)(normf_g + 256 * j + 4 * lane);
        for (int m = gw; m < T; m += NGW) { const float rs = rsqrtf(rss3[m] * (1.0f / DMODEL) + EPS); f32x4* o = (f32x4*)(out + (size_t)m * DMODEL) + lane;
#pragma unroll
            for (int j = 0; j < 4; ++j) o[64 * j] = o[64 * j] * rs * gv[j]; }
    }
#undef IN
#undef SEAM
}

#ifndef MK_SPLIT
#define MK_SPLIT 0
#endif
extern "C" void kernel_launch(void* const* d_in, const int* in_sizes, int n_in, void* d_out, int out_size, void* d_ws, size_t ws_size, hipStream_t stream) {
    static int grid = 0;
    if (grid == 0) {
        if (n_in != 15 || out_size != T * DMODEL || ws_size < WS_END) { fprintf(stderr, "kernel_launch: unexpected shapes (n_in %d out %d ws %zu)\n", n_in, out_size, ws_size); grid = -1; return; }
        int dev = 0, cus = 0, per_cu = 0;
        hipGetDevice(&dev); hipDeviceGetAttribute(&cus, hipDeviceAttributeMultiprocessorCount, dev);
        if (hipFuncSetAttribute((const void*)fwd_mega, hipFuncAttributeMaxDynamicSharedMemorySize, LDS_BYTES) != hipSuccess) { fprintf(stderr, "kernel_launch: hipFuncSetAttribute failed\n"); grid = -1; return; }
        if (hipOccupancyMaxActiveBlocksPerMultiprocessor(&per_cu, (const void*)fwd_mega, NTHR, LDS_BYTES) != hipSuccess || per_cu < 1) { fprintf(stderr, "kernel_launch: occupancy query says %d\n", per_cu); per_cu = 1; }
        (void)hipGetLastError();
        grid = cus * 1;
    }
    if (grid < 0) return;
    if (hipMemsetAsync(d_ws, 0, 16384, stream) != hipSuccess) { fprintf(stderr, "kernel_launch: memset failed\n"); return; }
    Args a{};
    for (int i = 0; i < 15; ++i) a.in[i] = (const float*)d_in[i];
    a.out = (float*)d_out; a.ws = (unsigned char*)d_ws;
#if MK_SPLIT
    for (int p = 0; p < 9; ++p) { a.ph_lo = p; a.ph_hi = p + 1; hipLaunchKernelGGL(fwd_mega, dim3(grid), dim3(NTHR), LDS_BYTES, stream, a); }
#else
    a.ph_lo = 0; a.ph_hi = 9;
    void* kargs[] = {&a};
    hipError_t e = hipLaunchCooperativeKernel((const void*)fwd_mega, dim3(grid), dim3(NTHR), kargs, LDS_BYTES, stream);
    if (e != hipSuccess) fprintf(stderr, "kernel_launch: cooperative launch failed: %s (grid %d)\n", hipGetErrorString(e), grid);
#endif
}
```

Before: 979.9 us.

## Pipeline mLSTM state loads, cache conv weights in LDS, widen phase-0 transposes

The mLSTM state pass now prefetches the next chunks' k/v into registers (double-buffered) and precomputes all chunk gate tables in one pass, so the per-chunk serial gate scan leaves the loop. Conv weights are cached in registers or LDS for the output pass, and conv8 loads are made branch-free. Phase-0 weight transposes use vectorised 64-wide tiles, and the row-group gate projection is split across two wave halves with an LDS reduction. PROBE_DUP debug hooks are added but are off by default. The price is more register and LDS use, plus extra block barriers in phase 0.

```diff
diff --git a/kernel.hip b/kernel.hip
--- a/kernel.hip
+++ b/kernel.hip
@@ -521,28 +521,30 @@
 __device__ __forceinline__ float silu(float v) { return v / (1.0f + __expf(-v)); }
 
 __device__ __forceinline__ void p0_transpose_item(const float* __restrict__ W, int ldw, int K, bf16_t* WT, int dest_row0, int src_col0, const float* __restrict__ kscale, LAS float* scr, int kb, int lane) {
-    const int k0 = 64 * kb;
-#pragma unroll 8
-    for (int i = 0; i < 32; ++i) { const int kk = 2 * i + (lane >> 5); const float sc = kscale ? kscale[k0 + kk] : 1.f; scr[kk * 33 + (lane & 31)] = W[(size_t)(k0 + kk) * ldw + src_col0 + (lane & 31)] * sc; }
+    const int k0 = 32 * kb, nq = lane & 15, kr = lane >> 4;
+    f32x4 v[8];
+#pragma unroll
+    for (int i = 0; i < 8; ++i) v[i] = *(const f32x4*)(W + (size_t)(k0 + 4 * i + kr) * ldw + src_col0 + 4 * nq);
+#pragma unroll
+    for (int i = 0; i < 8; ++i) { const int kk = 4 * i + kr; const float sc = kscale ? kscale[k0 + kk] : 1.f; LAS float* d = scr + kk * 65 + 4 * nq; d[0] = v[i][0] * sc; d[1] = v[i][1] * sc; d[2] = v[i][2] * sc; d[3] = v[i][3] * sc; }
     asm volatile("s_waitcnt lgkmcnt(0)" ::: "memory");
-    const int c = lane & 7;
-#pragma unroll
-    for (int j = 0; j < 4; ++j) { const int n = (lane >> 3) + 8 * j; const LAS float* s = scr + (8 * c) * 33 + n;
-        v4u o; o.x = pkbf(s[0 * 33], s[1 * 33]); o.y = pkbf(s[2 * 33], s[3 * 33]); o.z = pkbf(s[4 * 33], s[5 * 33]); o.w = pkbf(s[6 * 33], s[7 * 33]);
+    const int c = lane & 3;
+#pragma unroll
+    for (int j = 0; j < 4; ++j) { const int n = (lane >> 2) + 16 * j; const LAS float* s = scr + (8 * c) * 65 + n;
+        v4u o; o.x = pkbf(s[0 * 65], s[1 * 65]); o.y = pkbf(s[2 * 65], s[3 * 65]); o.z = pkbf(s[4 * 65], s[5 * 65]); o.w = pkbf(s[6 * 65], s[7 * 65]);
         *(v4u*)(WT + (size_t)(dest_row0 + n) * K + k0 + 8 * c) = o; }
     asm volatile("s_waitcnt lgkmcnt(0)" ::: "memory");
 }
-__device__ __forceinline__ void p0_row_group(const float* __restrict__ x, const float* __restrict__ g1, const float* __restrict__ w_in, const float* __restrict__ b_in,
-                                             bf16_t* xb, float* rstd1, float* gates, int grp, int lane) {
+__device__ __forceinline__ void p0_row_group_half(const float* __restrict__ x, const float* __restrict__ g1, const float* __restrict__ w_in, bf16_t* xb, int grp, int kh, int lane, f32x4& acc, float& ss) {
     const int m = lane & 15, kq = lane >> 4, row0 = 16 * grp;
-    const float* xr = x + (size_t)(row0 + m) * DMODEL + 8 * kq;
-    bf16_t* xo = xb + (size_t)(row0 + m) * DMODEL + 8 * kq;
+    const float* xr = x + (size_t)(row0 + m) * DMODEL + 512 * kh + 8 * kq;
+    bf16_t* xo = xb + (size_t)(row0 + m) * DMODEL + 512 * kh + 8 * kq;
     const int gsrc = (m < 8) ? 2048 + m : 3584 + m;
-    const float* wp = w_in + gsrc + (size_t)(8 * kq) * NIN;
-    const float* gp = g1 + 8 * kq;
-    f32x4 acc = {0.f, 0.f, 0.f, 0.f}; float ss = 0.f;
-#pragma unroll 2
-    for (int it = 0; it < 32; ++it) {
+    const float* wp = w_in + gsrc + (size_t)(512 * kh + 8 * kq) * NIN;
+    const float* gp = g1 + 512 * kh + 8 * kq;
+    acc = (f32x4){0.f, 0.f, 0.f, 0.f}; ss = 0.f;
+#pragma unroll 4
+    for (int it = 0; it < 16; ++it) {
         const f32x4 a0 = *(const f32x4*)(xr + 32 * it), a1 = *(const f32x4*)(xr + 32 * it + 4);
         const f32x4 s0 = *(const f32x4*)(gp + 32 * it), s1 = *(const f32x4*)(gp + 32 * it + 4);
         float bw[8];
@@ -556,6 +558,9 @@
 #pragma unroll
         for (int i = 0; i < 4; ++i) acc = __builtin_amdgcn_mfma_f32_16x16x4f32(a1[i], bw[4 + i] * s1[i], acc, 0, 0, 0);
     }
+}
+__device__ __forceinline__ void p0_row_group_finish(const float* __restrict__ b_in, float* rstd1, float* gates, int grp, int lane, f32x4 acc, float ss) {
+    const int m = lane & 15, kq = lane >> 4, row0 = 16 * grp;
     ss += __shfl_xor(ss, 16); ss += __shfl_xor(ss, 32);
     const float rstd = rsqrtf(ss * (1.0f / DMODEL) + EPS);
     if (kq == 0) rstd1[row0 + m] = rstd;
@@ -577,12 +582,15 @@
 }
 __device__ __forceinline__ void conv8(const bf16_t* zrow, int tpos, const float* __restrict__ cw, const float* __restrict__ cb, int ch0, float (&o)[8]) {
     const f32x4 b0 = *(const f32x4*)(cb + ch0), b1 = *(const f32x4*)(cb + ch0 + 4);
+    v4u r[4]; f32x4 w0[4], w1[4];
+#pragma unroll
+    for (int j = 0; j < 4; ++j) { const bool ok = (tpos - 3 + j) >= 0; r[j] = *(const v4u*)(zrow + (ok ? (long)(j - 3) * ZP : 0l)); w0[j] = *(const f32x4*)(cw + j * 1024 + ch0); w1[j] = *(const f32x4*)(cw + j * 1024 + ch0 + 4);
+        if (!ok) { w0[j] = (f32x4){0.f, 0.f, 0.f, 0.f}; w1[j] = (f32x4){0.f, 0.f, 0.f, 0.f}; } }
     o[0] = b0[0]; o[1] = b0[1]; o[2] = b0[2]; o[3] = b0[3]; o[4] = b1[0]; o[5] = b1[1]; o[6] = b1[2]; o[7] = b1[3];
 #pragma unroll
-    for (int j = 0; j < 4; ++j) { const int tt = tpos - 3 + j;
-        if (tt >= 0) { const v4u r = *(const v4u*)(zrow + (long)(j - 3) * ZP); const f32x4 w0 = *(const f32x4*)(cw + j * 1024 + ch0), w1 = *(const f32x4*)(cw + j * 1024 + ch0 + 4);
-            o[0] += w0[0] * bflo(r.x); o[1] += w0[1] * bfhi(r.x); o[2] += w0[2] * bflo(r.y); o[3] += w0[3] * bfhi(r.y);
-            o[4] += w1[0] * bflo(r.z); o[5] += w1[1] * bfhi(r.z); o[6] += w1[2] * bflo(r.w); o[7] += w1[3] * bfhi(r.w); } }
+    for (int j = 0; j < 4; ++j) {
+        o[0] += w0[j][0] * bflo(r[j].x); o[1] += w0[j][1] * bfhi(r[j].x); o[2] += w0[j][2] * bflo(r[j].y); o[3] += w0[j][3] * bfhi(r[j].y);
+        o[4] += w1[j][0] * bflo(r[j].z); o[5] += w1[j][1] * bfhi(r[j].z); o[6] += w1[j][2] * bflo(r[j].w); o[7] += w1[j][3] * bfhi(r[j].w); }
 #pragma unroll
     for (int i = 0; i < 8; ++i) o[i] = silu(o[i]);
 }
@@ -599,85 +607,128 @@
     for (int o = 1; o < 64; o <<= 1) v = fmaxf(v, __shfl_xor(v, o));
     return v;
 }
-constexpr int MS_KT = 0, MS_KT_BYTES = 16 * 72 * 2, MS_VT = 2 * MS_KT_BYTES, MS_VT_BYTES = 128 * 72 * 2;
+constexpr int MS_KT = 0, MS_KT_BYTES = 16 * 72 * 2, MS_VT = 2 * MS_KT_BYTES, MS_VT_BYTES = 128 * 72 * 2, MS_W = MS_VT + 2 * MS_VT_BYTES, MS_TAB = MS_W + 2048 * 4;
+struct MsRaw { v4u v0, v1, k0, k1, k2, k3; };
+__device__ __forceinline__ void ms_load(MsRaw& r, const bf16_t* vsrc, const bf16_t* ksrc, int c, int ks, bool kthr) {
+    r.v0 = *(const v4u*)(vsrc + (size_t)c * 64 * ZP); r.v1 = *(const v4u*)(vsrc + (size_t)c * 64 * ZP + 8);
+    const v4u z = {0u, 0u, 0u, 0u}; r.k0 = z; r.k1 = z; r.k2 = z; r.k3 = z;
+    if (kthr) { const bf16_t* kp = ksrc + (size_t)c * 64 * ZP; const int t = c * 64 + ks;
+        if (t >= 3) r.k0 = *(const v4u*)(kp - 3 * (long)ZP); if (t >= 2) r.k1 = *(const v4u*)(kp - 2 * (long)ZP); if (t >= 1) r.k2 = *(const v4u*)(kp - (long)ZP); r.k3 = *(const v4u*)kp; }
+}
+__device__ __forceinline__ void ms_tap(float (&o)[8], const v4u r, const float (&w)[8]) {
+    o[0] += w[0] * bflo(r.x); o[1] += w[1] * bfhi(r.x); o[2] += w[2] * bflo(r.y); o[3] += w[3] * bfhi(r.y); o[4] += w[4] * bflo(r.z); o[5] += w[5] * bfhi(r.z); o[6] += w[6] * bflo(r.w); o[7] += w[7] * bfhi(r.w);
+}
 __device__ __forceinline__ void mlstm_state_item(LAS unsigned char* lds, const bf16_t* __restrict__ Z, const float* __restrict__ gates, const float* __restrict__ conv_w, const float* __restrict__ conv_b,
                                                  bf16_t* CstT, float* nprev, float* mprev, int bh, int slice) {
     const int tid = threadIdx.x, lane = tid & 63, wave = __builtin_amdgcn_readfirstlane(tid >> 6);
     const int b = bh >> 2, h = bh & 3;
-    const int vs = tid >> 3, vpart = tid & 7;
-    const int ks = tid >> 1, kdp = tid & 1;
+    const int vs = lane, vpart = wave;
+    const int ks = lane, kdp = wave & 1; const bool kthr = tid < 128;
     const int kch = 512 + h * 128 + slice * 16 + 8 * kdp;
     const bf16_t* vsrc = Z + ((size_t)b * SEQ + vs) * ZP + 1024 + h * 128 + 16 * vpart;
-    const bf16_t* ksrc = Z + ((size_t)b * SEQ + ks) * ZP + kch;
-    f32x4 acc = {0.f, 0.f, 0.f, 0.f}; float nst = 0.f, m_prev = 0.f;
-    for (int c = 0; c < 32; ++c) {
-        const int buf = c & 1;
-        LAS bf16_t* kT = (LAS bf16_t*)(lds + MS_KT + buf * MS_KT_BYTES); LAS bf16_t* vT = (LAS bf16_t*)(lds + MS_VT + buf * MS_VT_BYTES);
-        float bcum, g; chunk_gates(gates, b, h, c, lane, bcum, g);
-        const float M63 = fmaxf(m_prev, wave_max(g)); const float w = expf(g - M63), decay = expf(m_prev - M63), blast = __shfl(bcum, 63);
-        { const int dv = 16 * wave + (lane & 15), dk0 = slice * 16 + 4 * (lane >> 4);
-          v2u o; o.x = pkbf(acc[0], acc[1]); o.y = pkbf(acc[2], acc[3]);
-          *(v2u*)(CstT + ((size_t)(bh * 32 + c) * 128 + dv) * 128 + dk0) = o;
-          if (wave == 0 && lane < 16) nprev[(size_t)(bh * 32 + c) * 128 + slice * 16 + lane] = nst;
-          if (slice == 0 && tid == 0) mprev[bh * 32 + c] = m_prev; }
-        { const v4u r0 = *(const v4u*)(vsrc + (size_t)c * 64 * ZP), r1 = *(const v4u*)(vsrc + (size_t)c * 64 * ZP + 8);
-          LAS bf16_t* d = vT + (16 * vpart) * 72 + vs;
-          d[0 * 72] = (bf16_t)(r0.x & 0xffff); d[1 * 72] = (bf16_t)(r0.x >> 16); d[2 * 72] = (bf16_t)(r0.y & 0xffff); d[3 * 72] = (bf16_t)(r0.y >> 16);
-          d[4 * 72] = (bf16_t)(r0.z & 0xffff); d[5 * 72] = (bf16_t)(r0.z >> 16); d[6 * 72] = (bf16_t)(r0.w & 0xffff); d[7 * 72] = (bf16_t)(r0.w >> 16);
-          d[8 * 72] = (bf16_t)(r1.x & 0xffff); d[9 * 72] = (bf16_t)(r1.x >> 16); d[10 * 72] = (bf16_t)(r1.y & 0xffff); d[11 * 72] = (bf16_t)(r1.y >> 16);
-          d[12 * 72] = (bf16_t)(r1.z & 0xffff); d[13 * 72] = (bf16_t)(r1.z >> 16); d[14 * 72] = (bf16_t)(r1.w & 0xffff); d[15 * 72] = (bf16_t)(r1.w >> 16); }
-        { const float ws = __shfl(w, (wave & 1) * 32 + (lane >> 1)) * 0.08838834764831845f;
-          if (tid < 128) { float kv[8]; conv8(ksrc + (size_t)c * 64 * ZP, c * 64 + ks, conv_w, conv_b, kch, kv);
-            LAS bf16_t* d = kT + (8 * kdp) * 72 + ks;
-#pragma unroll
-            for (int i = 0; i < 8; i += 2) { const unsigned p = pkbf(kv[i] * ws, kv[i + 1] * ws); d[i * 72] = (bf16_t)(p & 0xffff); d[(i + 1) * 72] = (bf16_t)(p >> 16); } } }
+    const bf16_t* ksrc = Z + ((size_t)b * SEQ + (kthr ? ks : 0)) * ZP + kch;
+    LAS float* wT = (LAS float*)(lds + MS_W); LAS float* MxT = (LAS float*)(lds + MS_TAB); LAS float* blT = MxT + 32; LAS float* decT = MxT + 64; LAS float* mpT = MxT + 96; LAS float* M63T = MxT + 128;
+    MsRaw A, B;
+    ms_load(A, vsrc, ksrc, 0, ks, kthr); ms_load(B, vsrc, ksrc, 1, ks, kthr);
+#pragma unroll
+    for (int cc = 0; cc < 4; ++cc) { const int c = wave + 8 * cc; float bcum, g; chunk_gates(gates, b, h, c, lane, bcum, g); wT[c * 64 + lane] = g;
+        const float mx = wave_max(g); if (lane == 63) { MxT[c] = mx; blT[c] = bcum; } }
+    __syncthreads();
+    if (tid == 0) { float m = 0.f; for (int c = 0; c < 32; ++c) { const float M63 = fmaxf(m, MxT[c]); decT[c] = expf(m - M63); mpT[c] = m; M63T[c] = M63; m = blT[c] + M63; } }
+    __syncthreads();
+    for (int i = tid; i < 2048; i += NTHR) wT[i] = expf(wT[i] - M63T[i >> 6]) * 0.08838834764831845f;
+    if (slice == 0 && tid < 32) mprev[bh * 32 + tid] = mpT[tid];
+    __syncthreads();
+    float cw[4][8], cb[8];
+#pragma unroll
+    for (int i = 0; i < 8; ++i) { cb[i] = conv_b[kch + i];
+#pragma unroll
+        for (int j = 0; j < 4; ++j) cw[j][i] = conv_w[j * 1024 + kch + i]; }
+    f32x4 acc = {0.f, 0.f, 0.f, 0.f}; float nst = 0.f;
+#define MS_WRITE(R, c, buf) do { LAS bf16_t* kT_ = (LAS bf16_t*)(lds + MS_KT + (buf) * MS_KT_BYTES); LAS bf16_t* vT_ = (LAS bf16_t*)(lds + MS_VT + (buf) * MS_VT_BYTES); \
+        { LAS bf16_t* d = vT_ + (16 * vpart) * 72 + vs; \
+          d[0 * 72] = (bf16_t)(R.v0.x & 0xffff); d[1 * 72] = (bf16_t)(R.v0.x >> 16); d[2 * 72] = (bf16_t)(R.v0.y & 0xffff); d[3 * 72] = (bf16_t)(R.v0.y >> 16); \
+          d[4 * 72] = (bf16_t)(R.v0.z & 0xffff); d[5 * 72] = (bf16_t)(R.v0.z >> 16); d[6 * 72] = (bf16_t)(R.v0.w & 0xffff); d[7 * 72] = (bf16_t)(R.v0.w >> 16); \
+          d[8 * 72] = (bf16_t)(R.v1.x & 0xffff); d[9 * 72] = (bf16_t)(R.v1.x >> 16); d[10 * 72] = (bf16_t)(R.v1.y & 0xffff); d[11 * 72] = (bf16_t)(R.v1.y >> 16); \
+          d[12 * 72] = (bf16_t)(R.v1.z & 0xffff); d[13 * 72] = (bf16_t)(R.v1.z >> 16); d[14 * 72] = (bf16_t)(R.v1.w & 0xffff); d[15 * 72] = (bf16_t)(R.v1.w >> 16); } \
+        if (kthr) { float kv[8]; _Pragma("unroll") for (int i = 0; i < 8; ++i) kv[i] = cb[i]; \
+            ms_tap(kv, R.k0, cw[0]); ms_tap(kv, R.k1, cw[1]); ms_tap(kv, R.k2, cw[2]); ms_tap(kv, R.k3, cw[3]); \
+            const float ws_ = wT[(c) * 64 + ks]; LAS bf16_t* d = kT_ + (8 * kdp) * 72 + ks; \
+            _Pragma("unroll") for (int i = 0; i < 8; i += 2) { const unsigned p = pkbf(silu(kv[i]) * ws_, silu(kv[i + 1]) * ws_); d[i * 72] = (bf16_t)(p & 0xffff); d[(i + 1) * 72] = (bf16_t)(p >> 16); } } } while (0)
+#define MS_COMPUTE(c, buf) do { const LAS bf16_t* kT_ = (const LAS bf16_t*)(lds + MS_KT + (buf) * MS_KT_BYTES); const LAS bf16_t* vT_ = (const LAS bf16_t*)(lds + MS_VT + (buf) * MS_VT_BYTES); \
+        const bf16x8 a0 = *(const LAS bf16x8*)(kT_ + (lane & 15) * 72 + 8 * (lane >> 4)), a1 = *(const LAS bf16x8*)(kT_ + (lane & 15) * 72 + 32 + 8 * (lane >> 4)); \
+        const bf16x8 b0 = *(const LAS bf16x8*)(vT_ + (16 * wave + (lane & 15)) * 72 + 8 * (lane >> 4)), b1 = *(const LAS bf16x8*)(vT_ + (16 * wave + (lane & 15)) * 72 + 32 + 8 * (lane >> 4)); \
+        const float decay = decT[c]; \
+        { const int dv = 16 * wave + (lane & 15), dk0 = slice * 16 + 4 * (lane >> 4); v2u o; o.x = pkbf(acc[0], acc[1]); o.y = pkbf(acc[2], acc[3]); \
+          *(v2u*)(CstT + ((size_t)(bh * 32 + (c)) * 128 + dv) * 128 + dk0) = o; \
+          if (wave == 0 && lane < 16) nprev[(size_t)(bh * 32 + (c)) * 128 + slice * 16 + lane] = nst; } \
+        acc = acc * decay; \
+        acc = __builtin_amdgcn_mfma_f32_16x16x32_bf16(a0, b0, acc, 0, 0, 0); acc = __builtin_amdgcn_mfma_f32_16x16x32_bf16(a1, b1, acc, 0, 0, 0); \
+        float ps = 0.f; _Pragma("unroll") for (int i = 0; i < 8; ++i) ps += __uint_as_float((unsigned)(unsigned short)a0[i] << 16) + __uint_as_float((unsigned)(unsigned short)a1[i] << 16); \
+        ps += __shfl_xor(ps, 16); ps += __shfl_xor(ps, 32); nst = decay * nst + ps; } while (0)
+    MS_WRITE(A, 0, 0); ms_load(A, vsrc, ksrc, 2, ks, kthr);
+    for (int c = 0; c < 32; c += 2) {
         __syncthreads();
-        { const bf16x8 a0 = *(const LAS bf16x8*)(kT + (lane & 15) * 72 + 8 * (lane >> 4)), a1 = *(const LAS bf16x8*)(kT + (lane & 15) * 72 + 32 + 8 * (lane >> 4));
-          const bf16x8 b0 = *(const LAS bf16x8*)(vT + (16 * wave + (lane & 15)) * 72 + 8 * (lane >> 4)), b1 = *(const LAS bf16x8*)(vT + (16 * wave + (lane & 15)) * 72 + 32 + 8 * (lane >> 4));
-          acc = acc * decay;
-          acc = __builtin_amdgcn_mfma_f32_16x16x32_bf16(a0, b0, acc, 0, 0, 0);
-          acc = __builtin_amdgcn_mfma_f32_16x16x32_bf16(a1, b1, acc, 0, 0, 0);
-          float ps = 0.f;
-#pragma unroll
-          for (int i = 0; i < 8; ++i) ps += __uint_as_float((unsigned)(unsigned short)a0[i] << 16) + __uint_as_float((unsigned)(unsigned short)a1[i] << 16);
-          ps += __shfl_xor(ps, 16); ps += __shfl_xor(ps, 32);
-          nst = decay * nst + ps; }
-        m_prev = blast + M63;
-    }
+        MS_COMPUTE(c, 0);
+        MS_WRITE(B, c + 1, 1); if (c + 3 < 32) ms_load(B, vsrc, ksrc, c + 3, ks, kthr);
+        __syncthreads();
+        MS_COMPUTE(c + 1, 1);
+        if (c + 2 < 32) { MS_WRITE(A, c + 2, 0); if (c + 4 < 32) ms_load(A, vsrc, ksrc, c + 4, ks, kthr); }
+    }
+#undef MS_WRITE
+#undef MS_COMPUTE
     __syncthreads();
 }
-constexpr int MO_QS = 0, MO_KS = 64 * 136 * 2, MO_VT = 2 * 64 * 136 * 2, MO_SP = MO_VT + 128 * 72 * 2, MO_TAB = MO_SP + 64 * 72 * 2;
+constexpr int MO_QS = 0, MO_KS = 64 * 136 * 2, MO_VT = 2 * 64 * 136 * 2, MO_SP = MO_VT + 128 * 72 * 2, MO_TAB = MO_SP + 64 * 72 * 2, MO_CW = MO_TAB + 4096;
 __device__ __forceinline__ void mlstm_out_item(LAS unsigned char* lds, const bf16_t* __restrict__ Z, const float* __restrict__ gates, const float* __restrict__ conv_w, const float* __restrict__ conv_b,
                                                const float* __restrict__ gnorm, const bf16_t* __restrict__ CstT, const float* __restrict__ nprev, const float* __restrict__ mprev, bf16_t* ym, int bh, int c) {
     const int tid = threadIdx.x, lane = tid & 63, wave = __builtin_amdgcn_readfirstlane(tid >> 6);
     const int b = bh >> 2, h = bh & 3, chunk = bh * 32 + c;
     LAS bf16_t* qs = (LAS bf16_t*)(lds + MO_QS); LAS bf16_t* ksm = (LAS bf16_t*)(lds + MO_KS); LAS bf16_t* vT = (LAS bf16_t*)(lds + MO_VT); LAS bf16_t* Sp = (LAS bf16_t*)(lds + MO_SP);
     LAS float* gT = (LAS float*)(lds + MO_TAB); LAS float* MT = gT + 64; LAS float* aT = gT + 128; LAS float* emT = gT + 192; LAS float* denT = gT + 256; LAS float* ssqT = gT + 320;
+    const LAS float* cwT = (const LAS float*)(lds + MO_CW);
     const float m_prev = mprev[chunk];
     const int s = tid >> 3, part = tid & 7; const size_t zrow = ((size_t)b * SEQ + c * 64 + s) * ZP;
-#pragma unroll
-    for (int hh = 0; hh < 2; ++hh) { float o[8]; const int ch = h * 128 + 16 * part + 8 * hh;
-        conv8(Z + zrow + ch, c * 64 + s, conv_w, conv_b, ch, o);
-        v4u w; w.x = pkbf(o[0], o[1]); w.y = pkbf(o[2], o[3]); w.z = pkbf(o[4], o[5]); w.w = pkbf(o[6], o[7]); *(LAS v4u*)(qs + s * 136 + 16 * part + 8 * hh) = w;
-        conv8(Z + zrow + 512 + ch, c * 64 + s, conv_w, conv_b, 512 + ch, o);
-        const float sc = 0.08838834764831845f;
-        w.x = pkbf(o[0] * sc, o[1] * sc); w.y = pkbf(o[2] * sc, o[3] * sc); w.z = pkbf(o[4] * sc, o[5] * sc); w.w = pkbf(o[6] * sc, o[7] * sc); *(LAS v4u*)(ksm + s * 136 + 16 * part + 8 * hh) = w; }
-    { const bf16_t* vsrc = Z + zrow + 1024 + h * 128 + 16 * part; const v4u r0 = *(const v4u*)vsrc, r1 = *(const v4u*)(vsrc + 8);
-      LAS bf16_t* d = vT + (16 * part) * 72 + s;
+    f32x4 npv[4];
+    { const float* np = nprev + (size_t)chunk * 128 + 16 * part;
+#pragma unroll
+      for (int k = 0; k < 4; ++k) npv[k] = *(const f32x4*)(np + 4 * k); }
+    const int dvg = h * 128 + 16 * wave + (lane & 15); const float gn = gnorm[dvg];
+    v4u rq[2][4], rk[2][4], rv[2]; bf16x8 cf[4];
+    { const int tpos = c * 64 + s;
+#pragma unroll
+      for (int hh = 0; hh < 2; ++hh)
+#pragma unroll
+        for (int j = 0; j < 4; ++j) { const long ro = (tpos - 3 + j >= 0) ? (long)(j - 3) * ZP : 0l; const bf16_t* p = Z + zrow + ro + h * 128 + 16 * part + 8 * hh; rq[hh][j] = *(const v4u*)p; rk[hh][j] = *(const v4u*)(p + 512); }
+      const int vsl = lane; const bf16_t* vsrc = Z + ((size_t)b * SEQ + c * 64 + vsl) * ZP + 1024 + h * 128 + 16 * wave; rv[0] = *(const v4u*)vsrc; rv[1] = *(const v4u*)(vsrc + 8);
+      const bf16_t* cp = CstT + ((size_t)chunk * 128 + 16 * wave + (lane & 15)) * 128 + 8 * (lane >> 4);
+#pragma unroll
+      for (int k = 0; k < 4; ++k) cf[k] = *(const bf16x8*)(cp + 32 * k); }
+    __builtin_amdgcn_sched_barrier(0);
+    if (wave == 0) { float bcum, g; chunk_gates(gates, b, h, c, lane, bcum, g);
+        float pm = g;
+#pragma unroll
+        for (int o = 1; o < 64; o <<= 1) { const float t = __shfl_up(pm, o); if (lane >= o) pm = fmaxf(pm, t); }
+        const float Mt = fmaxf(m_prev, pm);
+        gT[lane] = g; MT[lane] = Mt; aT[lane] = expf(m_prev - Mt); emT[lane] = expf(-(bcum + Mt)); }
+    { const int tpos = c * 64 + s;
+#pragma unroll
+      for (int isk = 0; isk < 2; ++isk)
+#pragma unroll
+        for (int hh = 0; hh < 2; ++hh) { const int ci = isk * 128 + 16 * part + 8 * hh; float o[8];
+            { const f32x4 b0 = *(const LAS f32x4*)(cwT + 4 * 256 + ci), b1 = *(const LAS f32x4*)(cwT + 4 * 256 + ci + 4); o[0] = b0[0]; o[1] = b0[1]; o[2] = b0[2]; o[3] = b0[3]; o[4] = b1[0]; o[5] = b1[1]; o[6] = b1[2]; o[7] = b1[3]; }
+#pragma unroll
+            for (int j = 0; j < 4; ++j) { const float ok = (tpos - 3 + j >= 0) ? 1.f : 0.f; const f32x4 w0 = *(const LAS f32x4*)(cwT + j * 256 + ci) * ok, w1 = *(const LAS f32x4*)(cwT + j * 256 + ci + 4) * ok; const v4u r = isk ? rk[hh][j] : rq[hh][j];
+                o[0] += w0[0] * bflo(r.x); o[1] += w0[1] * bfhi(r.x); o[2] += w0[2] * bflo(r.y); o[3] += w0[3] * bfhi(r.y); o[4] += w1[0] * bflo(r.z); o[5] += w1[1] * bfhi(r.z); o[6] += w1[2] * bflo(r.w); o[7] += w1[3] * bfhi(r.w); }
+            const float sc = isk ? 0.08838834764831845f : 1.f;
+#pragma unroll
+            for (int i = 0; i < 8; ++i) o[i] = silu(o[i]) * sc;
+            v4u w; w.x = pkbf(o[0], o[1]); w.y = pkbf(o[2], o[3]); w.z = pkbf(o[4], o[5]); w.w = pkbf(o[6], o[7]); *(LAS v4u*)((isk ? ksm : qs) + s * 136 + 16 * part + 8 * hh) = w; }
+      LAS bf16_t* d = vT + (16 * wave) * 72 + lane; const v4u r0 = rv[0], r1 = rv[1];
       d[0 * 72] = (bf16_t)(r0.x & 0xffff); d[1 * 72] = (bf16_t)(r0.x >> 16); d[2 * 72] = (bf16_t)(r0.y & 0xffff); d[3 * 72] = (bf16_t)(r0.y >> 16);
       d[4 * 72] = (bf16_t)(r0.z & 0xffff); d[5 * 72] = (bf16_t)(r0.z >> 16); d[6 * 72] = (bf16_t)(r0.w & 0xffff); d[7 * 72] = (bf16_t)(r0.w >> 16);
       d[8 * 72] = (bf16_t)(r1.x & 0xffff); d[9 * 72] = (bf16_t)(r1.x >> 16); d[10 * 72] = (bf16_t)(r1.y & 0xffff); d[11 * 72] = (bf16_t)(r1.y >> 16);
       d[12 * 72] = (bf16_t)(r1.z & 0xffff); d[13 * 72] = (bf16_t)(r1.z >> 16); d[14 * 72] = (bf16_t)(r1.w & 0xffff); d[15 * 72] = (bf16_t)(r1.w >> 16); }
-    if (wave == 0) { float bcum, g; chunk_gates(gates, b, h, c, lane, bcum, g);
-        float pm = g;
-#pragma unroll
-        for (int o = 1; o < 64; o <<= 1) { const float t = __shfl_up(pm, o); if (lane >= o) pm = fmaxf(pm, t); }
-        const float Mt = fmaxf(m_prev, pm);
-        gT[lane] = g; MT[lane] = Mt; aT[lane] = expf(m_prev - Mt); emT[lane] = expf(-(bcum + Mt)); }
-    bf16x8 cf[4];
-    { const bf16_t* cp = CstT + ((size_t)chunk * 128 + 16 * wave + (lane & 15)) * 128 + 8 * (lane >> 4);
-#pragma unroll
-      for (int k = 0; k < 4; ++k) cf[k] = *(const bf16x8*)(cp + 32 * k); }
     __syncthreads();
     { const int mt = wave >> 1;
 #pragma unroll
@@ -692,9 +743,9 @@
     __syncthreads();
     { const v4u r = *(const LAS v4u*)(Sp + s * 72 + 8 * part);
       float ds = (bflo(r.x) + bfhi(r.x)) + (bflo(r.y) + bfhi(r.y)) + (bflo(r.z) + bfhi(r.z)) + (bflo(r.w) + bfhi(r.w));
-      const float* np = nprev + (size_t)chunk * 128 + 16 * part; float qn = 0.f;
-#pragma unroll
-      for (int hh = 0; hh < 2; ++hh) { const v4u q = *(const LAS v4u*)(qs + s * 136 + 16 * part + 8 * hh); const f32x4 n0 = *(const f32x4*)(np + 8 * hh), n1 = *(const f32x4*)(np + 8 * hh + 4);
+      float qn = 0.f;
+#pragma unroll
+      for (int hh = 0; hh < 2; ++hh) { const v4u q = *(const LAS v4u*)(qs + s * 136 + 16 * part + 8 * hh); const f32x4 n0 = npv[2 * hh], n1 = npv[2 * hh + 1];
           qn += bflo(q.x) * n0[0] + bfhi(q.x) * n0[1] + bflo(q.y) * n0[2] + bfhi(q.y) * n0[3] + bflo(q.z) * n1[0] + bfhi(q.z) * n1[1] + bflo(q.w) * n1[2] + bfhi(q.w) * n1[3]; }
       ds += __shfl_xor(ds, 1); ds += __shfl_xor(ds, 2); ds += __shfl_xor(ds, 4);
       qn += __shfl_xor(qn, 1); qn += __shfl_xor(qn, 2); qn += __shfl_xor(qn, 4);
@@ -718,7 +769,7 @@
             float q = hv * hv; q += __shfl_xor(q, 1); q += __shfl_xor(q, 2); q += __shfl_xor(q, 4); q += __shfl_xor(q, 8);
             if ((lane & 15) == 0) ssqT[wave * 64 + tr] = q; }
     __syncthreads();
-    { const int dv = h * 128 + 16 * wave + (lane & 15); const float gn = gnorm[dv];
+    { const int dv = dvg;
 #pragma unroll
       for (int mt = 0; mt < 4; ++mt)
 #pragma unroll
@@ -815,29 +866,41 @@
     bf16_t* XB = (bf16_t*)(ws + WS_XB); bf16_t* MIX = XB; bf16_t* Z = (bf16_t*)(ws + WS_Z); bf16_t* HB = (bf16_t*)(ws + WS_H); bf16_t* X1B = (bf16_t*)(ws + WS_X1B);
     bf16_t* YM = (bf16_t*)((unsigned char*)out + OUT_YM); bf16_t* YF = (bf16_t*)((unsigned char*)out + OUT_YF); bf16_t* CstT = (bf16_t*)((unsigned char*)out + OUT_CST);
     const int lo = args.ph_lo, hi = args.ph_hi;
+#ifndef PROBE_DUP
+#define PROBE_DUP 0
+#endif
 #define IN(k) (lo <= (k) && (k) < hi)
-#define SEAM(k) do { if (IN(k) && IN((k) + 1)) xcd_barrier(bar); } while (0)
+#define REP(k) for (int rep_ = 0; rep_ < 1 + ((PROBE_DUP >> (k)) & 1); ++rep_)
+#define SEAM(k) do { if (IN(k) && IN((k) + 1)) { xcd_barrier(bar); if (PROBE_DUP & 256) xcd_barrier(bar); } } while (0)
     if (tid < 32) ((LAS unsigned*)(lds + MISC_OFF))[tid] = 0u;
     __syncthreads();
     XcdBarrier bar = xcd_barrier_post((unsigned*)ws, (volatile LAS unsigned*)(lds + MISC_OFF) + 8);
-    if (hi - lo > 1) grid.sync();
+    if (hi - lo > 1) { grid.sync(); if (PROBE_DUP & 512) grid.sync(); }
 
     if (IN(0)) {
         for (int i = bx * NTHR + tid; i < T; i += G * NTHR) { rss2[i] = 0.f; rss3[i] = 0.f; }
-        if (wave < 4) { for (int grp = vcu * 4 + wave; grp < T / 16; grp += G * 4) p0_row_group(x, norm1_g, w_in, b_in, XB, rstd1, gates, grp, lane); }
-        LAS float* scr = (LAS float*)(lds + wave * 16384);
-        constexpr int I_IN = 16 * 176, I_GU = 16 * 176, I_D = 44 * 32, I_BM = 8 * 32, I_BF = 8 * 32, I_O = 16 * 32;
+        for (int g0 = vcu * 4; g0 < T / 16; g0 += G * 4) {
+            const int grp = g0 + (wave & 3), kh = wave >> 2; f32x4 acc; float ss;
+            p0_row_group_half(x, norm1_g, w_in, XB, grp, kh, lane, acc, ss);
+            LAS float* ex = (LAS float*)(lds + 8 * 8448) + ((wave & 3) * 64 + lane) * 5;
+            if (kh == 1) { ex[0] = acc[0]; ex[1] = acc[1]; ex[2] = acc[2]; ex[3] = acc[3]; ex[4] = ss; }
+            __syncthreads();
+            if (kh == 0) { acc[0] += ex[0]; acc[1] += ex[1]; acc[2] += ex[2]; acc[3] += ex[3]; ss += ex[4]; p0_row_group_finish(b_in, rstd1, gates, grp, lane, acc, ss); }
+            __syncthreads();
+        }
+        LAS float* scr = (LAS float*)(lds + wave * 8448);
+        constexpr int I_IN = 32 * 88, I_GU = 32 * 88, I_D = 88 * 16, I_BM = 16 * 16, I_BF = 16 * 16, I_O = 32 * 16;
         constexpr int NITEMS = I_IN + I_GU + I_D + I_BM + I_BF + I_O;
         for (int it = gw; it < NITEMS; it += NGW) {
             int r = it;
-            if (r < I_IN) { const int kb = r / 176, nb = r % 176, d0 = 32 * nb; const int s0 = d0 + (d0 >= 2048 ? 8 : 0) + (d0 >= 3584 ? 8 : 0);
+            if (r < I_IN) { const int kb = r / 88, nb = r % 88, d0 = 64 * nb; const int s0 = d0 + (d0 >= 2048 ? 8 : 0) + (d0 >= 3584 ? 8 : 0);
                 p0_transpose_item(w_in, NIN, 1024, WinT, d0, s0, norm1_g, scr, kb, lane); continue; } r -= I_IN;
-            if (r < I_GU) { const int kb = r / 176, nb = r % 176, d0 = 32 * nb; const int tile = d0 >> 8, within = d0 & 255; const int j0 = tile * 128 + (within & 127);
+            if (r < I_GU) { const int kb = r / 88, nb = r % 88, d0 = 64 * nb; const int tile = d0 >> 8, within = d0 & 255; const int j0 = tile * 128 + (within & 127);
                 p0_transpose_item((within < 128) ? w_gate : w_up, DFF, 1024, WguT, d0, j0, norm2_g, scr, kb, lane); continue; } r -= I_GU;
-            if (r < I_D) { const int kb = r / 32, nb = r % 32; p0_transpose_item(w_down, 1024, DFF, WdT, 32 * nb, 32 * nb, nullptr, scr, kb, lane); continue; } r -= I_D;
-            if (r < I_BM) { const int kb = r / 32, nb = r % 32; p0_transpose_item(w_brm, 1024, 512, WbmT, 32 * nb, 32 * nb, nullptr, scr, kb, lane); continue; } r -= I_BM;
-            if (r < I_BF) { const int kb = r / 32, nb = r % 32; p0_transpose_item(w_brf, 1024, 512, WbfT, 32 * nb, 32 * nb, nullptr, scr, kb, lane); continue; } r -= I_BF;
-            { const int kb = r / 32, nb = r % 32; p0_transpose_item(w_out, 1024, 1024, WoutT, 32 * nb, 32 * nb, nullptr, scr, kb, lane); }
+            if (r < I_D) { const int kb = r / 16, nb = r % 16; p0_transpose_item(w_down, 1024, DFF, WdT, 64 * nb, 64 * nb, nullptr, scr, kb, lane); continue; } r -= I_D;
+            if (r < I_BM) { const int kb = r / 16, nb = r % 16; p0_transpose_item(w_brm, 1024, 512, WbmT, 64 * nb, 64 * nb, nullptr, scr, kb, lane); continue; } r -= I_BM;
+            if (r < I_BF) { const int kb = r / 16, nb = r % 16; p0_transpose_item(w_brf, 1024, 512, WbfT, 64 * nb, 64 * nb, nullptr, scr, kb, lane); continue; } r -= I_BF;
+            { const int kb = r / 16, nb = r % 16; p0_transpose_item(w_out, 1024, 1024, WoutT, 64 * nb, 64 * nb, nullptr, scr, kb, lane); }
         }
     }
     SEAM(0);
@@ -846,6 +909,7 @@
         pg8::Gemm g{XB, WinT, T, ZP, 1024}; pg8::StaticOrder S; S.init(T, ZP, G, bx);
         pg8::EpiInProj E{Z, rstd1, b_in};
         pg8::gemm_phase<pg8::EpiInProj, pg8::StaticOrder, true, true>(lds, g, S, E);
+        if (PROBE_DUP & 2) pg8::gemm_phase<pg8::EpiInProj, pg8::StaticOrder, true, true>(lds, g, S, E);
     }
     SEAM(1);
     if (IN(2)) {
@@ -854,18 +918,28 @@
         attn_body::attn_phase<attn_body::StaticOrder>((char*)lds_raw, AT, S);
         __syncthreads();
         for (int it = vcu; it < 256; it += G) mlstm_state_item(lds, Z, gates, conv_w, conv_b, CstT, nprev, mprev, it >> 3, it & 7);
+            if (PROBE_DUP & 4) { attn_body::attn_phase<attn_body::StaticOrder>((char*)lds_raw, AT, S); __syncthreads(); for (int it = vcu; it < 256; it += G) mlstm_state_item(lds, Z, gates, conv_w, conv_b, CstT, nprev, mprev, it >> 3, it & 7); }
     }
     SEAM(2);
     if (IN(3)) {
-        for (int it = vcu * 4; it < 1024; it += G * 4)
+        for (int it = vcu * 4; it < 1024; it += G * 4) {
+            { const int hq = ((it >> 5) & 3) * 128; LAS float* cwT = (LAS float*)(lds + MO_CW);
+              for (int i = tid; i < 5 * 256; i += NTHR) { const int j = i >> 8, ci = i & 255, ch = (ci < 128) ? hq + ci : 512 + hq + (ci - 128); cwT[i] = (j < 4) ? conv_w[j * 1024 + ch] : conv_b[ch]; }
+              __syncthreads(); }
             for (int j = 0; j < 4; ++j) mlstm_out_item(lds, Z, gates, conv_w, conv_b, mnorm_g, CstT, nprev, mprev, YM, (it + j) >> 5, (it + j) & 31);
-        __syncthreads();
+        if (PROBE_DUP & 8) for (int it = vcu * 4; it < 1024; it += G * 4)
+            for (int j = 0; j < 4; ++j) mlstm_out_item(lds, Z, gates, conv_w, conv_b, mnorm_g, CstT, nprev, mprev, YM, (it + j) >> 5, (it + j) & 31);
+            __syncthreads(); }
     }
     SEAM(3);
     if (IN(4)) {
         pg8::StaticOrder S; S.init(T, 1024, G, bx);
         { pg8::Gemm g{YM, WbmT, T, 1024, 512}; pg8::EpiBranch<0> E{MIX, Z}; pg8::gemm_phase<pg8::EpiBranch<0>, pg8::StaticOrder, true, true>(lds, g, S, E); }
         { pg8::Gemm g{YF, WbfT, T, 1024, 512}; pg8::EpiBranch<1> E{MIX, Z}; pg8::gemm_phase<pg8::EpiBranch<1>, pg8::StaticOrder, true, true>(lds, g, S, E); }
+        if (PROBE_DUP & 16) {
+        { pg8::Gemm g{YM, WbmT, T, 1024, 512}; pg8::EpiBranch<0> E{MIX, Z}; pg8::gemm_phase<pg8::EpiBranch<0>, pg8::StaticOrder, true, true>(lds, g, S, E); }
+        { pg8::Gemm g{YF, WbfT, T, 1024, 512}; pg8::EpiBranch<1> E{MIX, Z}; pg8::gemm_phase<pg8::EpiBranch<1>, pg8::StaticOrder, true, true>(lds, g, S, E); }
+        }
     }
     SEAM(4);
     if (IN(5)) {
@@ -878,6 +952,7 @@
         pg8::Gemm g{X1B, WguT, T, 2 * DFF, 1024}; pg8::StaticOrder S; S.init(T, 2 * DFF, G, bx);
         pg8::EpiSwiglu E{HB, rss2};
         pg8::gemm_phase<pg8::EpiSwiglu, pg8::StaticOrder, true, true>(lds, g, S, E);
+        if (PROBE_DUP & 64) pg8::gemm_phase<pg8::EpiSwiglu, pg8::StaticOrder, true, true>(lds, g, S, E);
     }
     SEAM(6);
     if (IN(7)) {
```

Result: faster. 888.8 us (-9.3%).
